# Kernel optimization log

Measured on AMD Instinct MI355X. Metric: run time of the kernel, lower is better.

Reference implementation:

```python
"""Hybrid streaming-encoder block (1 layer): parallel RWKV-7 time mixing and chunked Gated DeltaNet
branches sharing one pre-norm and one combined input projection, merged Griffin-style by per-channel
sigmoid gates, one output projection, then a gated MLP with a causal depthwise conv, final RMSNorm.

Inputs:  x (BATCH, SEQ, D_MODEL) float32 plus per-layer parameters with a leading DEPTH axis.
Output:  (BATCH, SEQ, D_MODEL).
"""
import jax, jax.numpy as jnp
from jax import lax
import numpy as np

D_MODEL = 1024
BATCH = 8
SEQ = 4096
DEPTH = 1

CHUNK = 64
RWKV_HEADS = 8
RWKV_HEAD_DIM = 64
RWKV_WIDTH = RWKV_HEADS * RWKV_HEAD_DIM
DECAY_LORA = 64
ICLR_LORA = 64
GATE_LORA = 128
GDN_HEADS = 4
GDN_HEAD_DIM = 128
GDN_WIDTH = GDN_HEADS * GDN_HEAD_DIM
GDN_CONV = 4
FFN_HIDDEN = 2816
FFN_CONV = 3
NORM_EPS = 1e-6
L2_EPS = 1e-6
RWKV_GN_EPS = 64e-5

RWKV_SHIFT_WIDTH = 3 * RWKV_WIDTH + DECAY_LORA + ICLR_LORA + GATE_LORA
IN_SPLITS = (RWKV_SHIFT_WIDTH, 3 * GDN_WIDTH, GDN_WIDTH, GDN_HEADS, GDN_HEADS, D_MODEL, D_MODEL)
IN_WIDTH = RWKV_SHIFT_WIDTH + 4 * GDN_WIDTH + 2 * GDN_HEADS + 2 * D_MODEL


def _split(t, sizes):
    cuts = [int(c) for c in np.cumsum(sizes)[:-1]]
    return jnp.split(t, cuts, axis=-1)


def rms_norm(t, gain, eps=NORM_EPS):
    tf = t.astype(jnp.float32)
    y = tf * lax.rsqrt(jnp.mean(tf * tf, axis=-1, keepdims=True) + eps)
    return (y * gain.astype(jnp.float32)).astype(t.dtype)


def l2norm(t):
    tf = t.astype(jnp.float32)
    return (tf * lax.rsqrt(jnp.sum(tf * tf, axis=-1, keepdims=True) + L2_EPS)).astype(t.dtype)


def causal_depthwise_conv(t, w):
    width = w.shape[0]
    T = t.shape[1]
    tp = jnp.pad(t, ((0, 0), (width - 1, 0), (0, 0)))
    out = tp[:, 0:T] * w[0]
    for i in range(1, width):
        out = out + tp[:, i:i + T] * w[i]
    return out


def token_shift(t):
    return jnp.pad(t, ((0, 0), (1, 0), (0, 0)))[:, :-1]


def group_norm_heads(y, w, b):
    yf = y.astype(jnp.float32)
    mean = jnp.mean(yf, axis=-1, keepdims=True)
    var = jnp.mean(jnp.square(yf - mean), axis=-1, keepdims=True)
    yn = (yf - mean) * lax.rsqrt(var + RWKV_GN_EPS)
    H, D = y.shape[-2], y.shape[-1]
    return (yn * w.reshape(H, D) + b.reshape(H, D)).astype(y.dtype)


def wkv7_scan(r, w, k, v, a, b):
    dtype = r.dtype
    B, T, H, D = r.shape
    xs = tuple(jnp.moveaxis(t.astype(jnp.float32), 1, 0) for t in (r, w, k, v, a, b))

    def step(S, inp):
        r_t, w_t, k_t, v_t, a_t, b_t = inp
        sa = jnp.einsum('bhvk,bhk->bhv', S, a_t)
        S = S * w_t[:, :, None, :] + sa[..., None] * b_t[:, :, None, :] + v_t[..., None] * k_t[:, :, None, :]
        y = jnp.einsum('bhvk,bhk->bhv', S, r_t)
        return S, y

    S0 = jnp.zeros((B, H, D, D), jnp.float32)
    _, y = lax.scan(step, S0, xs)
    return jnp.moveaxis(y, 0, 1).astype(dtype)


def rwkv7_mix(p, mu, w0, w2, a0, a2, g2, k_k, k_a, r_k, ln_w, ln_b):
    B, T, _ = p.shape
    p = p + (token_shift(p) - p) * mu
    r, k, v, wl, al, gl = _split(p, (RWKV_WIDTH, RWKV_WIDTH, RWKV_WIDTH, DECAY_LORA, ICLR_LORA, GATE_LORA))
    w_log = -jax.nn.softplus(-(w0 + jnp.tanh(wl) @ w2)) - 0.5
    a = jax.nn.sigmoid(a0 + al @ a2)
    g = jax.nn.sigmoid(gl) @ g2

    def heads(t):
        return t.reshape(B, T, RWKV_HEADS, RWKV_HEAD_DIM)

    kk = l2norm(heads(k * k_k))
    k = k * (1 + (a - 1) * k_a)
    r_h, k_h, v_h, a_h = heads(r), heads(k), heads(v), heads(a)
    decay = jnp.exp(-jnp.exp(heads(w_log).astype(jnp.float32)))
    y = wkv7_scan(r_h, decay, k_h, v_h, -kk, kk * a_h)
    y = group_norm_heads(y, ln_w, ln_b)
    y = y + jnp.sum(r_h * k_h * r_k, axis=-1, keepdims=True) * v_h
    return y.reshape(B, T, RWKV_WIDTH) * g


def chunk_gated_delta_rule(q, k, v, g, beta):
    dtype = v.dtype
    B, T, H, Dk = q.shape
    Dv = v.shape[-1]
    N = T // CHUNK

    def to_chunks(t):
        t = t.astype(jnp.float32).reshape((B, N, CHUNK, H) + t.shape[3:])
        return jnp.moveaxis(t, 3, 1)

    q = to_chunks(q) * (Dk ** -0.5)
    k, v, g, beta = to_chunks(k), to_chunks(v), to_chunks(g), to_chunks(beta)
    gc = jnp.cumsum(g, axis=-1)
    causal = jnp.tril(jnp.ones((CHUNK, CHUNK), bool))
    strict = jnp.tril(jnp.ones((CHUNK, CHUNK), bool), -1)
    diff = gc[..., :, None] - gc[..., None, :]
    decay = jnp.where(causal, jnp.exp(jnp.where(causal, diff, 0.0)), 0.0)
    k_beta = k * beta[..., None]
    v_beta = v * beta[..., None]
    Lmat = jnp.where(strict, jnp.einsum('bhncd,bhnsd->bhncs', k_beta, k) * decay, 0.0)
    eye = jnp.eye(CHUNK, dtype=jnp.float32)
    Tinv = lax.linalg.triangular_solve(Lmat + eye, jnp.broadcast_to(eye, Lmat.shape),
                                       left_side=True, lower=True, unit_diagonal=True)
    u = jnp.einsum('bhncs,bhnsd->bhncd', Tinv, v_beta)
    wk = jnp.einsum('bhncs,bhnsd->bhncd', Tinv, k_beta * jnp.exp(gc)[..., None])
    attn = jnp.where(causal, jnp.einsum('bhncd,bhnsd->bhncs', q, k) * decay, 0.0)
    q_dec = q * jnp.exp(gc)[..., None]
    g_last = gc[..., -1]
    k_dec = k * jnp.exp(g_last[..., None] - gc)[..., None]
    xs = (jnp.moveaxis(q_dec, 2, 0), jnp.moveaxis(wk, 2, 0), jnp.moveaxis(u, 2, 0),
          jnp.moveaxis(attn, 2, 0), jnp.moveaxis(k_dec, 2, 0), jnp.moveaxis(g_last, 2, 0))

    def step(S, inp):
        q_n, w_n, u_n, attn_n, k_n, gl_n = inp
        v_new = u_n - jnp.einsum('bhcd,bhde->bhce', w_n, S)
        o = jnp.einsum('bhcd,bhde->bhce', q_n, S) + jnp.einsum('bhcs,bhse->bhce', attn_n, v_new)
        S = S * jnp.exp(gl_n)[..., None, None] + jnp.einsum('bhcd,bhce->bhde', k_n, v_new)
        return S, o

    S0 = jnp.zeros((B, H, Dk, Dv), jnp.float32)
    _, o = lax.scan(step, S0, xs)
    o = jnp.transpose(o, (1, 0, 3, 2, 4)).reshape(B, T, H, Dv)
    return o.astype(dtype)


def gated_deltanet_mix(qkv, z, a_raw, b_raw, conv_w, a_log, dt_bias, norm_w):
    B, T, _ = qkv.shape
    qkv = jax.nn.silu(causal_depthwise_conv(qkv, conv_w))
    q, k, v = _split(qkv, (GDN_WIDTH, GDN_WIDTH, GDN_WIDTH))
    q = l2norm(q.reshape(B, T, GDN_HEADS, GDN_HEAD_DIM))
    k = l2norm(k.reshape(B, T, GDN_HEADS, GDN_HEAD_DIM))
    v = v.reshape(B, T, GDN_HEADS, GDN_HEAD_DIM)
    beta = jax.nn.sigmoid(b_raw)
    g = -jnp.exp(a_log.astype(jnp.float32)) * jax.nn.softplus(a_raw.astype(jnp.float32) + dt_bias.astype(jnp.float32))
    o = chunk_gated_delta_rule(q, k, v, g, beta)
    o = rms_norm(o, norm_w) * jax.nn.silu(z.reshape(B, T, GDN_HEADS, GDN_HEAD_DIM))
    return o.reshape(B, T, GDN_WIDTH)


def setup_inputs(seed: int = 0) -> dict:
    key = jax.random.key(seed)
    ks = jax.random.split(key, 32)
    L = DEPTH

    def nrm(k, shape, scale):
        return jax.random.normal(k, shape, jnp.float32) * scale

    dt = jnp.exp(jax.random.uniform(ks[17], (L, GDN_HEADS), minval=float(np.log(1e-3)), maxval=float(np.log(1e-1))))
    return {
        'x': nrm(ks[0], (BATCH, SEQ, D_MODEL), 1.0),
        'norm1_g': 1.0 + nrm(ks[1], (L, D_MODEL), 0.02),
        'w_in': nrm(ks[2], (L, D_MODEL, IN_WIDTH), D_MODEL ** -0.5),
        'rwkv_mu': jax.random.uniform(ks[3], (L, RWKV_SHIFT_WIDTH)),
        'rwkv_w0': jax.random.uniform(ks[4], (L, RWKV_WIDTH), minval=-6.5, maxval=-1.0),
        'rwkv_w2': nrm(ks[5], (L, DECAY_LORA, RWKV_WIDTH), 0.5 * DECAY_LORA ** -0.5),
        'rwkv_a0': nrm(ks[6], (L, RWKV_WIDTH), 0.1),
        'rwkv_a2': nrm(ks[7], (L, ICLR_LORA, RWKV_WIDTH), 0.5 * ICLR_LORA ** -0.5),
        'rwkv_g2': nrm(ks[8], (L, GATE_LORA, RWKV_WIDTH), GATE_LORA ** -0.5),
        'rwkv_k_k': 0.85 + nrm(ks[9], (L, RWKV_WIDTH), 0.05),
        'rwkv_k_a': 1.0 + nrm(ks[10], (L, RWKV_WIDTH), 0.05),
        'rwkv_r_k': nrm(ks[11], (L, RWKV_HEADS, RWKV_HEAD_DIM), 0.1),
        'rwkv_ln_w': 1.0 + nrm(ks[12], (L, RWKV_WIDTH), 0.02),
        'rwkv_ln_b': nrm(ks[13], (L, RWKV_WIDTH), 0.02),
        'rwkv_proj': nrm(ks[14], (L, RWKV_WIDTH, D_MODEL), RWKV_WIDTH ** -0.5),
        'gdn_conv_w': nrm(ks[15], (L, GDN_CONV, 3 * GDN_WIDTH), GDN_CONV ** -0.5),
        'gdn_a_log': jnp.log(jax.random.uniform(ks[16], (L, GDN_HEADS), minval=1.0, maxval=16.0)),
        'gdn_dt_bias': dt + jnp.log(-jnp.expm1(-dt)),
        'gdn_norm_w': 1.0 + nrm(ks[18], (L, GDN_HEAD_DIM), 0.02),
        'gdn_proj': nrm(ks[19], (L, GDN_WIDTH, D_MODEL), GDN_WIDTH ** -0.5),
        'w_out': nrm(ks[20], (L, D_MODEL, D_MODEL), D_MODEL ** -0.5),
        'norm2_g': 1.0 + nrm(ks[21], (L, D_MODEL), 0.02),
        'ffn_up': nrm(ks[22], (L, D_MODEL, 2 * FFN_HIDDEN), D_MODEL ** -0.5),
        'ffn_conv_w': nrm(ks[23], (L, FFN_CONV, 2 * FFN_HIDDEN), FFN_CONV ** -0.5),
        'ffn_down': nrm(ks[24], (L, FFN_HIDDEN, D_MODEL), FFN_HIDDEN ** -0.5),
        'final_g': 1.0 + nrm(ks[25], (D_MODEL,), 0.02),
    }


def reference(x, norm1_g, w_in, rwkv_mu, rwkv_w0, rwkv_w2, rwkv_a0, rwkv_a2, rwkv_g2, rwkv_k_k,
              rwkv_k_a, rwkv_r_k, rwkv_ln_w, rwkv_ln_b, rwkv_proj, gdn_conv_w, gdn_a_log, gdn_dt_bias,
              gdn_norm_w, gdn_proj, w_out, norm2_g, ffn_up, ffn_conv_w, ffn_down, final_g):
    for l in range(DEPTH):
        u = rms_norm(x, norm1_g[l])
        p = u @ w_in[l]
        p_rwkv, qkv, z, a_raw, b_raw, gate_a, gate_b = _split(p, IN_SPLITS)
        y_a = rwkv7_mix(p_rwkv, rwkv_mu[l], rwkv_w0[l], rwkv_w2[l], rwkv_a0[l], rwkv_a2[l], rwkv_g2[l],
                        rwkv_k_k[l], rwkv_k_a[l], rwkv_r_k[l], rwkv_ln_w[l], rwkv_ln_b[l]) @ rwkv_proj[l]
        y_b = gated_deltanet_mix(qkv, z, a_raw, b_raw, gdn_conv_w[l], gdn_a_log[l], gdn_dt_bias[l],
                                 gdn_norm_w[l]) @ gdn_proj[l]
        mixed = jax.nn.sigmoid(gate_a) * y_a + jax.nn.sigmoid(gate_b) * y_b
        x = x + mixed @ w_out[l]
        h = rms_norm(x, norm2_g[l]) @ ffn_up[l]
        h = causal_depthwise_conv(h, ffn_conv_w[l])
        h_gate, h_up = _split(h, (FFN_HIDDEN, FFN_HIDDEN))
        x = x + (jax.nn.silu(h_gate) * h_up) @ ffn_down[l]
    return rms_norm(x, final_g)
```

## Files before the change

### kernel.hip

```cpp
#include <hip/hip_runtime.h>
#include <hip/hip_cooperative_groups.h>
#include <cstdio>
#include <cstdint>
namespace cg = cooperative_groups;
namespace pg8 {
#define PG8_LAS __attribute__((address_space(3)))
typedef unsigned short bf16_t;
typedef short bf16x8 __attribute__((ext_vector_type(8)));
typedef float f32x4 __attribute__((ext_vector_type(4)));
typedef unsigned u32x4 __attribute__((ext_vector_type(4)));
constexpr int BM = 256, BK = 64, HALF = 128, HTB = HALF * BK * 2  , STAGE_BYTES = 8 * HTB, NXCD = 8, WGM = 8;

__host__ __device__ __forceinline__ int lds_byte(int r, int c) { const int st = (r >> 4) * 2 + (c >> 5), rr = r & 15, cc = c & 31, ob = rr * 64 + cc * 2; return st * 1024 + (ob ^ (((ob >> 9) & 1) << 5)); }
__host__ __device__ __forceinline__ void stage_rc(int b, int& R, int& C) { const int st = b / 1024, sb = b % 1024, swz = sb ^ (((sb >> 9) & 1) << 5); R = (st >> 1) * 16 + swz / 64; C = (st & 1) * 32 + (swz % 64) / 2; }
__host__ __device__ __forceinline__ int perm32(int rho) { const int n = rho >> 4, i = rho & 15; return 8 * (i >> 2) + 4 * n + (i & 3); }

struct Unit { int pm, pn; };
struct Gemm { const bf16_t* A; const bf16_t* Bt; int M, N, K; };

struct StaticOrder {
    int nM, nN, nwg, G, c;
    __host__ __device__ void init(int M, int N, int G_, int c_) { nM = M / BM; nN = N / BM; nwg = nM * nN; G = G_; c = c_; }
    __host__ __device__ bool next(int i, Unit& u) const {
        const long L = (long)i * G + c; if (L >= nwg) return false;
        int wgid = (int)L; { const int q = nwg / NXCD, r = nwg % NXCD, xcd = wgid % NXCD, off = wgid / NXCD; wgid = (xcd < r ? xcd * (q + 1) : r * (q + 1) + (xcd - r) * q) + off; }
        const int nig = WGM * nN, gid = wgid / nig, fm = gid * WGM, gsz = (nM - fm) < WGM ? (nM - fm) : WGM;
        u.pm = fm + ((wgid % nig) % gsz); u.pn = (wgid % nig) / gsz; return true;
    }
    __device__ __forceinline__ void a_ready(const Unit&) const {}
    __device__ __forceinline__ void done(const Unit&) const {}
};

__device__ __forceinline__ unsigned cvt_pk_bf16(float lo, float hi) { unsigned r; asm volatile("v_cvt_pk_bf16_f32 %0, %1, %2" : "=v"(r) : "v"(lo), "v"(hi)); return r; }
typedef float f32x2 __attribute__((ext_vector_type(2)));
template <class Epi, class Sched, bool ALIGN_EPI = false, bool SP2 = false>
__device__ __forceinline__ void gemm_phase(PG8_LAS unsigned char* lds, const Gemm g, const Sched& S, const Epi& E) {
    const int tid = threadIdx.x, wid = __builtin_amdgcn_readfirstlane(tid >> 6), lane = tid & 63, wr = wid >> 2, wc = wid & 3, fr = lane & 15, fq = lane >> 4;
    const int K = g.K, nt = K / BK;
    unsigned voffA[2], voffB[2];
#pragma unroll
    for (int i = 0; i < 2; ++i) { int R, C; stage_rc(tid * 16 + i * 8192, R, C); const int Rb = Epi::PERM ? ((R & ~31) + perm32(R & 31)) : R;
        voffA[i] = (unsigned)(R * K + C) * 2u; voffB[i] = (unsigned)(Rb * K + C) * 2u; }
    const size_t kstep = (size_t)(BK * 2);
    const size_t hstep = (size_t)HALF * K * 2;
    const size_t tstep = 2 * hstep;
    const unsigned ldsw = (unsigned)wid * 1024u;
    const int aoff = lds_byte(wr * 64 + fr, fq * 8), boff = lds_byte(wc * 32 + fr, fq * 8);
#define PG8_SA(b, h) (((b) * 2 + (h)) * HTB)
#define PG8_SB(b, h) ((4 + (b) * 2 + (h)) * HTB)
#define PG8_STAGE(bufoff, gbase, voff) do { _Pragma("unroll") for (int _i = 0; _i < 2; ++_i) \
        __builtin_amdgcn_global_load_lds((const unsigned*)((const char*)(gbase) + (voff)[_i]), (PG8_LAS unsigned*)(lds + (bufoff) + ldsw + _i * 8192), 16, 0, 0); } while (0)
#define PG8_LDA(dst, b, h) do { _Pragma("unroll") for (int m = 0; m < 4; ++m) _Pragma("unroll") for (int k = 0; k < 2; ++k) dst[m][k] = *(const PG8_LAS bf16x8*)(lds + PG8_SA(b, h) + aoff + m * 2048 + k * 1024); } while (0)
#define PG8_LDB(dst, b, h) do { _Pragma("unroll") for (int n = 0; n < 2; ++n) _Pragma("unroll") for (int k = 0; k < 2; ++k) dst[n][k] = *(const PG8_LAS bf16x8*)(lds + PG8_SB(b, h) + boff + n * 2048 + k * 1024); } while (0)
#define PG8_MMA(ai, bj, At, Bt) do { __builtin_amdgcn_s_setprio(1); _Pragma("unroll") for (int m = 0; m < 4; ++m) _Pragma("unroll") for (int n = 0; n < 2; ++n) _Pragma("unroll") for (int k = 0; k < 2; ++k) \
        acc[ai][bj][m][n] = __builtin_amdgcn_mfma_f32_16x16x32_bf16(Bt[n][k], At[m][k], acc[ai][bj][m][n], 0, 0, 0); __builtin_amdgcn_s_setprio(0); } while (0)
#define PG8_WAIT_V(n) asm volatile("s_waitcnt vmcnt(" #n ")" ::: "memory")
#define PG8_WAIT_L(n) asm volatile("s_waitcnt lgkmcnt(" #n ")" ::: "memory")
#define PG8_BAR __builtin_amdgcn_s_barrier()
#define PG8_SCHED __builtin_amdgcn_sched_barrier(0)
    Unit cur, nxt; int ui = 0;
    if (!S.next(0, cur)) return;
    f32x4 acc[2][2][4][2];
#pragma unroll
    for (int a = 0; a < 2; ++a)
#pragma unroll
        for (int b = 0; b < 2; ++b)
#pragma unroll
            for (int m = 0; m < 4; ++m)
#pragma unroll
                for (int n = 0; n < 2; ++n) acc[a][b][m][n] = (f32x4){0.f, 0.f, 0.f, 0.f};
    bf16x8 At[4][2], B0[2][2], B1[2][2];
    const char* cA = (const char*)g.A + (size_t)cur.pm * tstep; const char* cB = (const char*)g.Bt + (size_t)cur.pn * tstep;
    S.a_ready(cur);
    if constexpr (SP2) {
        PG8_STAGE(PG8_SB(0, 0), cB, voffB); PG8_STAGE(PG8_SB(0, 1), cB + hstep, voffB); PG8_STAGE(PG8_SA(0, 0), cA, voffA); PG8_STAGE(PG8_SA(0, 1), cA + hstep, voffA);
        if (wr == 1) PG8_BAR;
        PG8_WAIT_V(2); PG8_BAR;
        PG8_STAGE(PG8_SB(1, 0), cB + kstep, voffB); PG8_STAGE(PG8_SA(1, 0), cA + kstep, voffA); PG8_STAGE(PG8_SB(1, 1), cB + hstep + kstep, voffB);
        PG8_WAIT_V(6); PG8_BAR;
    } else {
        PG8_STAGE(PG8_SB(0, 0), cB, voffB); PG8_STAGE(PG8_SA(0, 0), cA, voffA); PG8_STAGE(PG8_SB(0, 1), cB + hstep, voffB); PG8_STAGE(PG8_SA(0, 1), cA + hstep, voffA);
        if (wr == 1) PG8_BAR;
        PG8_WAIT_V(4); PG8_BAR;
        PG8_STAGE(PG8_SB(1, 0), cB + kstep, voffB); PG8_STAGE(PG8_SA(1, 0), cA + kstep, voffA); PG8_STAGE(PG8_SB(1, 1), cB + hstep + kstep, voffB);
        PG8_WAIT_V(6); PG8_BAR;
    }
    for (;;) {
        const bool has_next = S.next(ui + 1, nxt);
        const char* nA = has_next ? (const char*)g.A + (size_t)nxt.pm * tstep : cA; const char* nB = has_next ? (const char*)g.Bt + (size_t)nxt.pn * tstep : cB;
        for (int t = 0; t < nt; t += 2) {
            const bool last = (t == nt - 2);
            const char* a1 = cA + (size_t)(t + 1) * kstep;
            const char* a2 = last ? nA : cA + (size_t)(t + 2) * kstep; const char* b2 = last ? nB : cB + (size_t)(t + 2) * kstep;
            const char* a3 = a2 + kstep; const char* b3 = b2 + kstep;
            if (last && has_next) S.a_ready(nxt);
            if constexpr (SP2) {
            PG8_LDB(B0, 0, 0); PG8_LDB(B1, 0, 1); PG8_SCHED; PG8_LDA(At, 0, 0); PG8_STAGE(PG8_SA(1, 1), a1 + hstep, voffA);
            PG8_WAIT_V(8); PG8_WAIT_L(0); PG8_BAR; PG8_MMA(0, 0, At, B0); PG8_MMA(0, 1, At, B1); PG8_BAR; PG8_SCHED;
            PG8_LDA(At, 0, 1); PG8_STAGE(PG8_SB(0, 0), b2, voffB); PG8_STAGE(PG8_SB(0, 1), b2 + hstep, voffB); PG8_STAGE(PG8_SA(0, 0), a2, voffA);
            PG8_WAIT_V(8); PG8_WAIT_L(0); PG8_BAR; PG8_MMA(1, 0, At, B0); PG8_MMA(1, 1, At, B1); PG8_BAR; PG8_SCHED;
            PG8_LDB(B0, 1, 0); PG8_LDB(B1, 1, 1); PG8_SCHED; PG8_LDA(At, 1, 0); PG8_STAGE(PG8_SA(0, 1), a2 + hstep, voffA);
            PG8_WAIT_V(8); PG8_WAIT_L(0); PG8_BAR; PG8_MMA(0, 0, At, B0); PG8_MMA(0, 1, At, B1); PG8_BAR; PG8_SCHED;
            PG8_LDA(At, 1, 1); PG8_STAGE(PG8_SB(1, 0), b3, voffB); PG8_STAGE(PG8_SB(1, 1), b3 + hstep, voffB); PG8_STAGE(PG8_SA(1, 0), a3, voffA);
            PG8_WAIT_V(8); PG8_WAIT_L(0); PG8_BAR; PG8_MMA(1, 0, At, B0); PG8_MMA(1, 1, At, B1); PG8_BAR; PG8_SCHED;
            } else {
            PG8_LDB(B0, 0, 0); PG8_SCHED; PG8_LDA(At, 0, 0); PG8_STAGE(PG8_SA(1, 1), a1 + hstep, voffA);
            PG8_WAIT_L(8); PG8_BAR; PG8_WAIT_L(0); PG8_MMA(0, 0, At, B0); PG8_BAR; PG8_SCHED;
            PG8_LDB(B1, 0, 1); PG8_STAGE(PG8_SB(0, 0), b2, voffB);
            PG8_BAR; PG8_WAIT_L(0); PG8_MMA(0, 1, At, B1); PG8_BAR;
            PG8_LDA(At, 0, 1); PG8_STAGE(PG8_SA(0, 0), a2, voffA);
            PG8_BAR; PG8_WAIT_L(0); PG8_MMA(1, 0, At, B0); PG8_BAR; PG8_SCHED;
            PG8_STAGE(PG8_SB(0, 1), b2 + hstep, voffB);
            PG8_WAIT_V(6); PG8_BAR; PG8_MMA(1, 1, At, B1); PG8_BAR;
            PG8_LDB(B0, 1, 0); PG8_SCHED; PG8_LDA(At, 1, 0); PG8_STAGE(PG8_SA(0, 1), a2 + hstep, voffA);
            PG8_WAIT_L(8); PG8_BAR; PG8_WAIT_L(0); PG8_MMA(0, 0, At, B0); PG8_BAR; PG8_SCHED;
            PG8_LDB(B1, 1, 1); PG8_STAGE(PG8_SB(1, 0), b3, voffB);
            PG8_BAR; PG8_WAIT_L(0); PG8_MMA(0, 1, At, B1); PG8_BAR;
            PG8_LDA(At, 1, 1); PG8_STAGE(PG8_SA(1, 0), a3, voffA);
            PG8_BAR; PG8_WAIT_L(0); PG8_MMA(1, 0, At, B0); PG8_BAR; PG8_SCHED;
            PG8_STAGE(PG8_SB(1, 1), b3 + hstep, voffB);
            PG8_WAIT_V(6); PG8_BAR; PG8_MMA(1, 1, At, B1); PG8_BAR;
            }
        }
        if constexpr (ALIGN_EPI) { if (wr == 0) PG8_BAR; }
        if constexpr (!Epi::AFTER_DRAIN) { E(acc, cur, wr, wc, fr, fq); S.done(cur); }
        if (!has_next) break;
#pragma unroll
        for (int a = 0; a < 2; ++a)
#pragma unroll
            for (int b = 0; b < 2; ++b)
#pragma unroll
                for (int m = 0; m < 4; ++m)
#pragma unroll
                    for (int n = 0; n < 2; ++n) acc[a][b][m][n] = (f32x4){0.f, 0.f, 0.f, 0.f};
        cur = nxt; cA = nA; cB = nB; ++ui;
        if constexpr (ALIGN_EPI) { if (wr == 1) PG8_BAR; }
    }
    PG8_WAIT_V(0);
    if constexpr (!ALIGN_EPI) { if (wr == 0) PG8_BAR; }
    PG8_BAR;
    if constexpr (Epi::AFTER_DRAIN) { E.fused(acc, cur, wr, wc, fr, fq, lds, wid, lane); S.done(cur); }
#undef PG8_SA
#undef PG8_SB
#undef PG8_STAGE
#undef PG8_LDA
#undef PG8_LDB
#undef PG8_MMA
#undef PG8_WAIT_V
#undef PG8_WAIT_L
#undef PG8_BAR
#undef PG8_SCHED
}
}

#define LAS __attribute__((address_space(3)))
typedef unsigned short bf16;
typedef unsigned u32x4 __attribute__((ext_vector_type(4)));
typedef unsigned u32x2 __attribute__((ext_vector_type(2)));
typedef float f32x4 __attribute__((ext_vector_type(4)));
typedef float f32x2 __attribute__((ext_vector_type(2)));

constexpr int NWAVES = 8;
constexpr int M_TOK = 32768, TSEQ = 4096, DM = 1024;
constexpr int NP1 = 5888;
constexpr int FFH = 2816, FF2 = 5632;
constexpr size_t MiB = 1u << 20;
constexpr size_t WS_CTL = 0, CTL_ZERO_BYTES = 1 * MiB;
constexpr size_t CTL_RS2 = 256 * 1024, CTL_RS3 = 384 * 1024;
constexpr size_t WS_WIN = 1 * MiB, WS_WPROJ = 13 * MiB, WS_WOUT = 15 * MiB, WS_WLORA = 17 * MiB;
constexpr size_t WS_PG = 18 * MiB, WS_PZ = 146 * MiB, WS_PQ = 178 * MiB, WS_XN = 274 * MiB;
constexpr size_t WS_GV = 338 * MiB, WS_R = 370 * MiB, WS_K = 402 * MiB, WS_V = 434 * MiB, WS_KK = 466 * MiB;
constexpr size_t WS_ALPHA = 498 * MiB, WS_BETA = 499 * MiB;
constexpr size_t WS_BP = 178 * MiB, WS_G = 210 * MiB, WS_WUP = 242 * MiB, WS_WDN = 253 * MiB;
constexpr size_t WS_GQ = 274 * MiB, WS_GK = 306 * MiB;
constexpr size_t WS_YAB = 274 * MiB, WS_MIX = 370 * MiB, WS_X2B = 434 * MiB;
constexpr size_t WS_H = 18 * MiB, WS_ACT = 274 * MiB;
constexpr size_t WS_NEED = 512 * MiB;
constexpr size_t DO_PR = 0, DO_ALORA = 112 * MiB, DO_DEC = 0, DO_Y = 64 * MiB, DO_O = 96 * MiB;

constexpr int LDS_BYTES = 147456;
#ifndef PHMASK
#define PHMASK 0xFFFFu
#endif

__device__ __forceinline__ float bf_lo(unsigned u) { return __uint_as_float(u << 16); }
__device__ __forceinline__ float bf_hi(unsigned u) { return __uint_as_float(u & 0xffff0000u); }
__device__ __forceinline__ unsigned pk2(float lo, float hi) { return pg8::cvt_pk_bf16(lo, hi); }
__device__ __forceinline__ void unpack8(const u32x4 u, float (&f)[8]) {
    f[0] = bf_lo(u.x); f[1] = bf_hi(u.x); f[2] = bf_lo(u.y); f[3] = bf_hi(u.y); f[4] = bf_lo(u.z); f[5] = bf_hi(u.z); f[6] = bf_lo(u.w); f[7] = bf_hi(u.w);
}
__device__ __forceinline__ u32x4 pack8(const float (&f)[8]) { u32x4 o; o.x = pk2(f[0], f[1]); o.y = pk2(f[2], f[3]); o.z = pk2(f[4], f[5]); o.w = pk2(f[6], f[7]); return o; }
__device__ __forceinline__ float sigmoidf_(float x) { return __builtin_amdgcn_rcpf(1.0f + __expf(-x)); }
__device__ __forceinline__ float siluf_(float x) { return x * sigmoidf_(x); }
#define LDS_WAIT() asm volatile("s_waitcnt lgkmcnt(0)" ::: "memory")
#define WG_BAR() do { asm volatile("s_waitcnt lgkmcnt(0)" ::: "memory"); __builtin_amdgcn_s_barrier(); asm volatile("" ::: "memory"); } while (0)

template <int CTRL> __device__ __forceinline__ float dppf(float x) {
    return __int_as_float(__builtin_amdgcn_update_dpp(0, __float_as_int(x), CTRL, 0xF, 0xF, true));
}
__device__ __forceinline__ float red16(float x) { x += dppf<0xB1>(x); x += dppf<0x4E>(x); x += dppf<0x141>(x); x += dppf<0x140>(x); return x; }
__device__ __forceinline__ float red8(float x) { x += dppf<0xB1>(x); x += dppf<0x4E>(x); x += dppf<0x141>(x); return x; }
__device__ __forceinline__ float wave_sum(float v) {
#pragma unroll
    for (int o = 1; o < 64; o <<= 1) v += __shfl_xor(v, o);
    return v;
}

#define GAS __attribute__((address_space(1)))
#define XB_TMO      128
#define XB_XCNT(j)  (256  + 64 * (j))
#define XB_XSUB(j)  (1280 + 64 * (j))
#define XB_XGEN(j)  (2304 + 64 * (j))
#define XB_TOP      3328
#define XB_TOPGEN   3392
#define XCD_BAR_WORDS 3456
#define XB_SPIN_CAP (1u << 18)

__device__ __forceinline__ unsigned xb_ld(unsigned* p)              { return __hip_atomic_load(p, __ATOMIC_RELAXED, __HIP_MEMORY_SCOPE_AGENT); }
__device__ __forceinline__ unsigned xb_add(unsigned* p, unsigned v) { return __hip_atomic_fetch_add(p, v, __ATOMIC_RELAXED, __HIP_MEMORY_SCOPE_AGENT); }
__device__ __forceinline__ unsigned xb_xcc_id() { return (unsigned)__builtin_amdgcn_s_getreg((3 << 11) | 20) & 0xFu; }
#define XB_SPIN(cond, bar) do { unsigned _sp = 0; while (cond) { __builtin_amdgcn_s_sleep(1); \
    if ((++_sp & 255u) == 0u) { if (xb_ld(&(bar)[XB_TMO])) break; if (_sp > XB_SPIN_CAP) { atomicAdd(&(bar)[XB_TMO], 1u); break; } } } } while (0)

struct XcdBarrier {
    unsigned* bar; unsigned x;
    volatile LAS unsigned* st;
};

__device__ __forceinline__ XcdBarrier xcd_barrier_post(unsigned* bar, volatile LAS unsigned* st) {
    XcdBarrier b; b.bar = bar; b.x = xb_xcc_id(); b.st = st;
    if (threadIdx.x == 0) (void)xb_add(&bar[XB_XCNT(b.x)], 1u);
    return b;
}
__device__ __forceinline__ void xcd_barrier_complete(unsigned* bar, unsigned x, unsigned& nloc, unsigned& nx) {
    const unsigned G = gridDim.x * gridDim.y * gridDim.z;
    unsigned sum, cnt, mine, sp = 0u;
    for (;;) {
        sum = 0u; cnt = 0u; mine = 0u;
#pragma unroll
        for (unsigned j = 0; j < 16; ++j) { const unsigned c = xb_ld(&bar[XB_XCNT(j)]); sum += c; cnt += (c > 0u) ? 1u : 0u; mine = (j == x) ? c : mine; }
        if (sum == G) break;
        __builtin_amdgcn_s_sleep(1);
        if ((++sp & 255u) == 0u) { if (xb_ld(&bar[XB_TMO])) break; if (sp > XB_SPIN_CAP) { atomicAdd(&bar[XB_TMO], 1u); break; } }
    }
    nloc = mine > 0u ? mine : 1u; nx = cnt > 0u ? cnt : 1u;
}

__device__ __forceinline__ void xcd_barrier(const XcdBarrier& b) {
    asm volatile("s_waitcnt vmcnt(0)" ::: "memory");
    __syncthreads();
    if (threadIdx.x == 0) {
        unsigned* bar = b.bar;
        __builtin_amdgcn_s_waitcnt(0);
        unsigned nloc = b.st[0], nx = b.st[1];
        const unsigned old = xb_add(&bar[XB_XSUB(b.x)], 1u);
        const unsigned gen = old / nloc;
        if (old + 1u == (gen + 1u) * nloc) {
            __builtin_amdgcn_fence(__ATOMIC_RELEASE, "agent");
            asm volatile("s_waitcnt vmcnt(0)" ::: "memory");
            const unsigned og = xb_add(&bar[XB_TOP], 1u);
            const unsigned tg = og / nx;
            if (og + 1u == (tg + 1u) * nx) xb_add(&bar[XB_TOPGEN], 1u);
            else XB_SPIN(xb_ld(&bar[XB_TOPGEN]) == tg, bar);
            __builtin_amdgcn_fence(__ATOMIC_ACQUIRE, "agent");
            xb_add(&bar[XB_XGEN(b.x)], 1u);
            asm volatile("s_waitcnt vmcnt(0)" ::: "memory");
        } else {
            XB_SPIN(xb_ld(&bar[XB_XGEN(b.x)]) == gen, bar);
            __builtin_amdgcn_fence(__ATOMIC_ACQUIRE, "agent");
            asm volatile("s_waitcnt vmcnt(0)" ::: "memory");
        }
    }
    __syncthreads();
}

__device__ __forceinline__ void tr_item(const float* __restrict__ W, int ldw, int src_col, int k0, bf16* __restrict__ WT, int ldk, int dst_row,
                                        const float* __restrict__ gain, LAS float* scr, int lane) {
#pragma unroll 8
    for (int i = 0; i < 32; ++i) { const int kk = 2 * i + (lane >> 5); float g = gain ? gain[k0 + kk] : 1.0f;
        scr[kk * 33 + (lane & 31)] = W[(size_t)(k0 + kk) * ldw + src_col + (lane & 31)] * g; }
    LDS_WAIT(); asm volatile("" ::: "memory");
    const int c = lane & 7;
#pragma unroll
    for (int j = 0; j < 4; ++j) { const int n = (lane >> 3) + 8 * j; const LAS float* s = scr + (8 * c) * 33 + n;
        u32x4 o; o.x = pk2(s[0 * 33], s[1 * 33]); o.y = pk2(s[2 * 33], s[3 * 33]); o.z = pk2(s[4 * 33], s[5 * 33]); o.w = pk2(s[6 * 33], s[7 * 33]);
        *(u32x4*)(WT + (size_t)(dst_row + n) * ldk + k0 + 8 * c) = o; }
    LDS_WAIT(); asm volatile("" ::: "memory");
}

struct EpiP1 {
    static constexpr bool PERM = true, AFTER_DRAIN = false;
    bf16 *PR, *PQ, *PZ, *PG;
    __device__ __forceinline__ void operator()(const pg8::f32x4 (&acc)[2][2][4][2], const pg8::Unit& u, int wr, int wc, int fr, int fq) const {
        bf16* base; int ld, ct; const int pn = u.pn;
        if (pn < 7) { base = PR; ld = 1792; ct = pn; } else if (pn < 13) { base = PQ; ld = 1536; ct = pn - 7; } else if (pn < 15) { base = PZ; ld = 512; ct = pn - 13; } else { base = PG; ld = 2048; ct = pn - 15; }
        const int row0 = u.pm * 256 + wr * 64 + fr, col0 = ct * 256 + wc * 32 + 8 * fq;
#pragma unroll
        for (int ai = 0; ai < 2; ++ai)
#pragma unroll
            for (int m = 0; m < 4; ++m) { bf16* rowp = base + (size_t)(row0 + ai * 128 + m * 16) * ld + col0;
#pragma unroll
                for (int bj = 0; bj < 2; ++bj) { const pg8::f32x4 v0 = acc[ai][bj][m][0], v1 = acc[ai][bj][m][1];
                    u32x4 w; w.x = pk2(v0[0], v0[1]); w.y = pk2(v0[2], v0[3]); w.z = pk2(v1[0], v1[1]); w.w = pk2(v1[2], v1[3]);
                    *(u32x4*)(rowp + bj * 128) = w; } }
    }
};
struct EpiP3 {
    static constexpr bool PERM = true, AFTER_DRAIN = false;
    float* DEC; bf16* K; const bf16* KK; bf16* BP; bf16* G; const float *w0, *a0, *k_a;
    __device__ __forceinline__ void operator()(const pg8::f32x4 (&acc)[2][2][4][2], const pg8::Unit& u, int wr, int wc, int fr, int fq) const {
        const int grp = u.pn >> 1;
        const int row0 = u.pm * 256 + wr * 64 + fr, col0 = (u.pn & 1) * 256 + wc * 32 + 8 * fq;
#pragma unroll
        for (int ai = 0; ai < 2; ++ai)
#pragma unroll
            for (int m = 0; m < 4; ++m) {
#pragma unroll
                for (int bj = 0; bj < 2; ++bj) {
                    const int col = col0 + bj * 128;
                    const size_t off = (size_t)(row0 + ai * 128 + m * 16) * 512 + col;
                    const pg8::f32x4 v0 = acc[ai][bj][m][0], v1 = acc[ai][bj][m][1];
                    float v[8] = {v0[0], v0[1], v0[2], v0[3], v1[0], v1[1], v1[2], v1[3]};
                    if (grp == 0) {
                        const f32x4 pa = *(const f32x4*)(w0 + col), pb = *(const f32x4*)(w0 + col + 4);
                        const float p0[8] = {pa[0], pa[1], pa[2], pa[3], pb[0], pb[1], pb[2], pb[3]};
                        float d[8];
#pragma unroll
                        for (int e = 0; e < 8; ++e) d[e] = __expf(-0.60653065971f * sigmoidf_(p0[e] + v[e]));
                        *(f32x4*)(DEC + off) = (f32x4){d[0], d[1], d[2], d[3]}; *(f32x4*)(DEC + off + 4) = (f32x4){d[4], d[5], d[6], d[7]};
                    } else if (grp == 1) {
                        const f32x4 pa = *(const f32x4*)(a0 + col), pb = *(const f32x4*)(a0 + col + 4), pc = *(const f32x4*)(k_a + col), pd = *(const f32x4*)(k_a + col + 4);
                        const float p0[8] = {pa[0], pa[1], pa[2], pa[3], pb[0], pb[1], pb[2], pb[3]}, p1[8] = {pc[0], pc[1], pc[2], pc[3], pd[0], pd[1], pd[2], pd[3]};
                        float kr[8], kkv[8], kp[8], bp[8];
                        unpack8(*(const u32x4*)(K + off), kr); unpack8(*(const u32x4*)(KK + off), kkv);
#pragma unroll
                        for (int e = 0; e < 8; ++e) { const float a = sigmoidf_(p0[e] + v[e]); kp[e] = kr[e] * (1.0f + (a - 1.0f) * p1[e]); bp[e] = kkv[e] * a; }
                        *(u32x4*)(K + off) = pack8(kp); *(u32x4*)(BP + off) = pack8(bp);
                    } else {
                        *(u32x4*)(G + off) = pack8(v);
                    }
                    asm volatile("" ::: "memory");
                }
            }
    }
};
struct EpiP6 {
    static constexpr bool PERM = true, AFTER_DRAIN = false;
    const bf16* PG; bf16* MIX;
    __device__ __forceinline__ void operator()(const pg8::f32x4 (&acc)[2][2][4][2], const pg8::Unit& u, int wr, int wc, int fr, int fq) const {
        const int which = u.pm >= 128 ? 1 : 0, pm = u.pm - 128 * which, pn = u.pn - 4 * which;
        const int row0 = pm * 256 + wr * 64 + fr, col0 = pn * 256 + wc * 32 + 8 * fq;
#pragma unroll
        for (int ai = 0; ai < 2; ++ai)
#pragma unroll
            for (int m = 0; m < 4; ++m) { const size_t r = (size_t)(row0 + ai * 128 + m * 16);
#pragma unroll
                for (int bj = 0; bj < 2; ++bj) { const int col = col0 + bj * 128;
                    const pg8::f32x4 v0 = acc[ai][bj][m][0], v1 = acc[ai][bj][m][1];
                    float v[8] = {v0[0], v0[1], v0[2], v0[3], v1[0], v1[1], v1[2], v1[3]}, g[8];
                    unpack8(*(const u32x4*)(PG + r * 2048 + which * 1024 + col), g);
#pragma unroll
                    for (int e = 0; e < 8; ++e) v[e] *= sigmoidf_(g[e]);
                    if (which) { float pv[8]; unpack8(*(const u32x4*)(MIX + r * 1024 + col), pv);
#pragma unroll
                        for (int e = 0; e < 8; ++e) v[e] += pv[e]; }
                    *(u32x4*)(MIX + r * 1024 + col) = pack8(v); } asm volatile("" ::: "memory"); }
    }
};
struct EpiRes {
    static constexpr bool PERM = true, AFTER_DRAIN = false;
    const float* BASE; float* OUT; bf16* OUTB; float* RSACC; int row_off;
    __device__ __forceinline__ void operator()(const pg8::f32x4 (&acc)[2][2][4][2], const pg8::Unit& u, int wr, int wc, int fr, int fq) const {
        const int row0 = row_off + u.pm * 256 + wr * 64 + fr, col0 = u.pn * 256 + wc * 32 + 8 * fq;
#pragma unroll
        for (int ai = 0; ai < 2; ++ai)
#pragma unroll
            for (int m = 0; m < 4; ++m) { const size_t r = (size_t)(row0 + ai * 128 + m * 16); float ss = 0.f;
#pragma unroll
                for (int bj = 0; bj < 2; ++bj) { const size_t off = r * 1024 + col0 + bj * 128;
                    const f32x4 b0 = *(const f32x4*)(BASE + off), b1 = *(const f32x4*)(BASE + off + 4);
                    const pg8::f32x4 v0 = acc[ai][bj][m][0], v1 = acc[ai][bj][m][1];
                    float v[8] = {v0[0] + b0[0], v0[1] + b0[1], v0[2] + b0[2], v0[3] + b0[3], v1[0] + b1[0], v1[1] + b1[1], v1[2] + b1[2], v1[3] + b1[3]};
#pragma unroll
                    for (int e = 0; e < 8; ++e) ss += v[e] * v[e];
                    *(f32x4*)(OUT + off) = (f32x4){v[0], v[1], v[2], v[3]}; *(f32x4*)(OUT + off + 4) = (f32x4){v[4], v[5], v[6], v[7]};
                    if (OUTB) *(u32x4*)(OUTB + off) = pack8(v); }
                ss += __shfl_xor(ss, 16); ss += __shfl_xor(ss, 32);
                if (fq == 0) atomicAdd(RSACC + r, ss); asm volatile("" ::: "memory"); }
    }
};
struct EpiP8 {
    static constexpr bool PERM = true, AFTER_DRAIN = false;
    bf16* H; const float* RSACC; int row_off;
    __device__ __forceinline__ void operator()(const pg8::f32x4 (&acc)[2][2][4][2], const pg8::Unit& u, int wr, int wc, int fr, int fq) const {
        const int row0 = u.pm * 256 + wr * 64 + fr, col0 = u.pn * 256 + wc * 32 + 8 * fq;
#pragma unroll
        for (int ai = 0; ai < 2; ++ai)
#pragma unroll
            for (int m = 0; m < 4; ++m) { const int r = row0 + ai * 128 + m * 16; const float rs = __frsqrt_rn(RSACC[row_off + r] * (1.0f / 1024.0f) + 1e-6f);
#pragma unroll
                for (int bj = 0; bj < 2; ++bj) { const pg8::f32x4 v0 = acc[ai][bj][m][0] * rs, v1 = acc[ai][bj][m][1] * rs;
                    u32x4 w; w.x = pk2(v0[0], v0[1]); w.y = pk2(v0[2], v0[3]); w.z = pk2(v1[0], v1[1]); w.w = pk2(v1[2], v1[3]);
                    *(u32x4*)(H + (size_t)r * FF2 + col0 + bj * 128) = w; } asm volatile("" ::: "memory"); }
    }
};
struct PairOrder {
    pg8::StaticOrder base;
    __device__ void init(int G, int c) { base.init(M_TOK, 1024, G, c); }
    __device__ bool next(int i, pg8::Unit& u) const { pg8::Unit b; if (!base.next(i >> 1, b)) return false; const int w = i & 1; u.pm = b.pm + 128 * w; u.pn = b.pn + 4 * w; return true; }
    __device__ __forceinline__ void a_ready(const pg8::Unit&) const {}
    __device__ __forceinline__ void done(const pg8::Unit&) const {}
};

constexpr int TS = 16;
constexpr int RW_STEP = 336, RW_BUF = TS * RW_STEP;
constexpr int GD_STEP = 276, GD_BUF = TS * GD_STEP;
constexpr int GD_LDS_OFF = 2 * RW_BUF;

__device__ __forceinline__ void rwkv_scan(LAS float* lds, const bf16* __restrict__ R, const bf16* __restrict__ Kp, const bf16* __restrict__ KK, const bf16* __restrict__ BP,
                                          const float* __restrict__ DEC, const bf16* __restrict__ V, bf16* __restrict__ Y, int tid, int lane, int wave) {
    const int pair = blockIdx.x >> 2, s = blockIdx.x & 3, b = pair >> 3, h = pair & 7;
    const size_t mrow0 = (size_t)b * TSEQ; const int colh = h * 64; const int i = tid;
    const int a_arr = i >> 7, a_step = (i & 127) >> 3, a_seg = i & 7;
    const bf16* srcA0 = (a_arr == 0 ? R : Kp) + (mrow0 + a_step) * 512 + colh + a_seg * 8;
    const bf16* srcA1 = (a_arr == 0 ? KK : BP) + (mrow0 + a_step) * 512 + colh + a_seg * 8;
    const int d_step = i >> 4, d_seg = i & 15;
    const float* srcD = DEC + (mrow0 + d_step) * 512 + colh + d_seg * 4;
    const int v_step = (i >> 1) & 15, v_seg = i & 1;
    const bf16* srcV = V + (mrow0 + v_step) * 512 + colh + 16 * s + v_seg * 8;
    const int dA0 = a_step * RW_STEP + (a_arr == 0 ? 0 : 128) + a_seg * 8;
    const int dA1 = a_step * RW_STEP + (a_arr == 0 ? 192 : 256) + a_seg * 8;
    const float sg1 = a_arr == 0 ? -1.0f : 1.0f;
    const int dD = d_step * RW_STEP + 64 + d_seg * 4, dV = v_step * RW_STEP + 320 + v_seg * 8;
    const int kq = lane & 15, rl = wave * 4 + (lane >> 4);
    float S0 = 0.f, S1 = 0.f, S2 = 0.f, S3 = 0.f;
    u32x4 gA0, gA1, gV; f32x4 gD;
    gV = (u32x4){0u, 0u, 0u, 0u};
    constexpr size_t CH = (size_t)TS * 512;
#define RW_LOAD(c) do { gA0 = *(const u32x4*)(srcA0 + (size_t)(c) * CH); gA1 = *(const u32x4*)(srcA1 + (size_t)(c) * CH); gD = *(const f32x4*)(srcD + (size_t)(c) * CH); \
        if (i < 32) gV = *(const u32x4*)(srcV + (size_t)(c) * CH); } while (0)
#define RW_WRITE(B) do { float f[8]; unpack8(gA0, f); *(LAS f32x4*)((B) + dA0) = (f32x4){f[0], f[1], f[2], f[3]}; *(LAS f32x4*)((B) + dA0 + 4) = (f32x4){f[4], f[5], f[6], f[7]}; \
        unpack8(gA1, f); *(LAS f32x4*)((B) + dA1) = (f32x4){f[0] * sg1, f[1] * sg1, f[2] * sg1, f[3] * sg1}; *(LAS f32x4*)((B) + dA1 + 4) = (f32x4){f[4] * sg1, f[5] * sg1, f[6] * sg1, f[7] * sg1}; \
        *(LAS f32x4*)((B) + dD) = gD; \
        if (i < 32) { unpack8(gV, f); *(LAS f32x4*)((B) + dV) = (f32x4){f[0], f[1], f[2], f[3]}; *(LAS f32x4*)((B) + dV + 4) = (f32x4){f[4], f[5], f[6], f[7]}; } } while (0)
    RW_LOAD(0); RW_WRITE(lds); WG_BAR();
    constexpr int NCH = TSEQ / TS;
    for (int c = 0; c < NCH; ++c) {
        if (c + 1 < NCH) RW_LOAD(c + 1);
        const LAS float* B = lds + (c & 1) * RW_BUF;
        float ykeep = 0.f;
#pragma unroll
        for (int st = 0; st < TS; ++st) {
            const LAS float* P = B + st * RW_STEP;
            const f32x4 rr = *(const LAS f32x4*)(P + kq * 4), ww = *(const LAS f32x4*)(P + 64 + kq * 4), kk = *(const LAS f32x4*)(P + 128 + kq * 4),
                        aa = *(const LAS f32x4*)(P + 192 + kq * 4), bb = *(const LAS f32x4*)(P + 256 + kq * 4);
            const float vv = P[320 + rl];
            float sa = S0 * aa[0] + S1 * aa[1] + S2 * aa[2] + S3 * aa[3];
            const float t0 = S0 * ww[0] + vv * kk[0], t1 = S1 * ww[1] + vv * kk[1], t2 = S2 * ww[2] + vv * kk[2], t3 = S3 * ww[3] + vv * kk[3];
            sa = red16(sa);
            S0 = sa * bb[0] + t0; S1 = sa * bb[1] + t1; S2 = sa * bb[2] + t2; S3 = sa * bb[3] + t3;
            float y = S0 * rr[0] + S1 * rr[1] + S2 * rr[2] + S3 * rr[3];
            y = red16(y);
            ykeep = (kq == st) ? y : ykeep;
        }
        { const unsigned short yb = (unsigned short)(pk2(ykeep, 0.f) & 0xffffu); Y[(mrow0 + (size_t)c * TS + kq) * 512 + colh + 16 * s + rl] = yb; }
        if (c + 1 < NCH) { LAS float* Bn = lds + ((c + 1) & 1) * RW_BUF; RW_WRITE(Bn); }
        WG_BAR();
    }
#undef RW_LOAD
#undef RW_WRITE
}

__device__ __forceinline__ void gdn_scan(LAS float* lds, const bf16* __restrict__ GQ, const bf16* __restrict__ GK, const bf16* __restrict__ GV,
                                         const float* __restrict__ ALPHA, const float* __restrict__ BETA, bf16* __restrict__ O, int tid, int lane, int wave) {
    const int pair = blockIdx.x >> 3, s = blockIdx.x & 7, b = pair >> 2, h = pair & 3;
    const size_t mrow0 = (size_t)b * TSEQ; const int colh = h * 128; const int i = tid - 256;
    const int q_step = i >> 4, q_seg = i & 15;
    const bf16* srcQ = GQ + (mrow0 + q_step) * 512 + colh + q_seg * 8;
    const bf16* srcK = GK + (mrow0 + q_step) * 512 + colh + q_seg * 8;
    const int v_step = (i >> 1) & 15, v_seg = i & 1;
    const bf16* srcV = GV + (mrow0 + v_step) * 512 + colh + 16 * s + v_seg * 8;
    const float* srcBv = BETA + (mrow0 + v_step) * 4 + h;
    const int s_step = i & 15;
    const float* srcAl = ALPHA + (mrow0 + s_step) * 4 + h; const float* srcBe = BETA + (mrow0 + s_step) * 4 + h;
    const int dQ = q_step * GD_STEP + q_seg * 8, dK = dQ + 128, dV = v_step * GD_STEP + 256 + v_seg * 8, dS = s_step * GD_STEP + 272;
    const int kq = lane & 15, rl = (wave - 4) * 4 + (lane >> 4);
    float S[8];
#pragma unroll
    for (int e = 0; e < 8; ++e) S[e] = 0.f;
    u32x4 gQ, gK, gV; float gBv = 0.f, gAl = 0.f, gBe = 0.f;
    gV = (u32x4){0u, 0u, 0u, 0u};
    constexpr size_t CH = (size_t)TS * 512; constexpr size_t CH4 = (size_t)TS * 4;
#define GD_LOAD(c) do { gQ = *(const u32x4*)(srcQ + (size_t)(c) * CH); gK = *(const u32x4*)(srcK + (size_t)(c) * CH); \
        if (i < 32) { gV = *(const u32x4*)(srcV + (size_t)(c) * CH); gBv = srcBv[(size_t)(c) * CH4]; } \
        else if (i < 48) { gAl = srcAl[(size_t)(c) * CH4]; gBe = srcBe[(size_t)(c) * CH4]; } } while (0)
#define GD_WRITE(B) do { float f[8]; unpack8(gQ, f); *(LAS f32x4*)((B) + dQ) = (f32x4){f[0], f[1], f[2], f[3]}; *(LAS f32x4*)((B) + dQ + 4) = (f32x4){f[4], f[5], f[6], f[7]}; \
        unpack8(gK, f); *(LAS f32x4*)((B) + dK) = (f32x4){f[0], f[1], f[2], f[3]}; *(LAS f32x4*)((B) + dK + 4) = (f32x4){f[4], f[5], f[6], f[7]}; \
        if (i < 32) { unpack8(gV, f); *(LAS f32x4*)((B) + dV) = (f32x4){f[0] * gBv, f[1] * gBv, f[2] * gBv, f[3] * gBv}; *(LAS f32x4*)((B) + dV + 4) = (f32x4){f[4] * gBv, f[5] * gBv, f[6] * gBv, f[7] * gBv}; } \
        else if (i < 48) { *(LAS f32x2*)((B) + dS) = (f32x2){gAl * gBe, gAl}; } } while (0)
    LAS float* base = lds + GD_LDS_OFF;
    GD_LOAD(0); GD_WRITE(base); WG_BAR();
    constexpr int NCH = TSEQ / TS;
    for (int c = 0; c < NCH; ++c) {
        if (c + 1 < NCH) GD_LOAD(c + 1);
        const LAS float* B = base + (c & 1) * GD_BUF;
        float okeep = 0.f;
#pragma unroll
        for (int st = 0; st < TS; ++st) {
            const LAS float* P = B + st * GD_STEP;
            const f32x4 q0 = *(const LAS f32x4*)(P + kq * 4), q1 = *(const LAS f32x4*)(P + 64 + kq * 4), k0 = *(const LAS f32x4*)(P + 128 + kq * 4), k1 = *(const LAS f32x4*)(P + 192 + kq * 4);
            const float bv = P[256 + rl]; const f32x2 sc = *(const LAS f32x2*)(P + 272);
            float sa = S[0] * k0[0] + S[1] * k0[1] + S[2] * k0[2] + S[3] * k0[3] + S[4] * k1[0] + S[5] * k1[1] + S[6] * k1[2] + S[7] * k1[3];
            float T[8];
#pragma unroll
            for (int e = 0; e < 8; ++e) T[e] = S[e] * sc[1];
            sa = red16(sa);
            const float cc = bv - sc[0] * sa;
            S[0] = T[0] + cc * k0[0]; S[1] = T[1] + cc * k0[1]; S[2] = T[2] + cc * k0[2]; S[3] = T[3] + cc * k0[3];
            S[4] = T[4] + cc * k1[0]; S[5] = T[5] + cc * k1[1]; S[6] = T[6] + cc * k1[2]; S[7] = T[7] + cc * k1[3];
            float o = S[0] * q0[0] + S[1] * q0[1] + S[2] * q0[2] + S[3] * q0[3] + S[4] * q1[0] + S[5] * q1[1] + S[6] * q1[2] + S[7] * q1[3];
            o = red16(o);
            okeep = (kq == st) ? o : okeep;
        }
        { const unsigned short ob = (unsigned short)(pk2(okeep, 0.f) & 0xffffu); O[(mrow0 + (size_t)c * TS + kq) * 512 + colh + 16 * s + rl] = ob; }
        if (c + 1 < NCH) { LAS float* Bn = base + ((c + 1) & 1) * GD_BUF; GD_WRITE(Bn); }
        WG_BAR();
    }
#undef GD_LOAD
#undef GD_WRITE
}

struct Args { const float* in[26]; float* out; unsigned char* ws; int never; int pad; };
enum { I_X = 0, I_N1G, I_WIN, I_MU, I_W0, I_W2, I_A0, I_A2, I_G2, I_KK, I_KA, I_RK, I_LNW, I_LNB, I_RPROJ, I_GCONV, I_ALOG, I_DTB, I_GNW, I_GPROJ, I_WOUT, I_N2G, I_FUP, I_FCONV, I_FDN, I_FING };

__global__ void __launch_bounds__(NWAVES * 64, 2) hybrid_fwd(Args args) {
    extern __shared__ __attribute__((aligned(16))) unsigned char lds_raw[];
    cg::grid_group grid = cg::this_grid();
    LAS unsigned char* lds = (LAS unsigned char*)lds_raw;
    const int tid = threadIdx.x, lane = tid & 63, wave = __builtin_amdgcn_readfirstlane(tid >> 6);
    const int G = gridDim.x, bx = blockIdx.x;
    const int gw = bx * NWAVES + wave, NGW = G * NWAVES;
    unsigned char* ws_top = args.ws; unsigned char* dob_top = (unsigned char*)args.out;
#define DECL_PTRS() \
    GAS unsigned char* wsg = (GAS unsigned char*)ws_top; GAS unsigned char* dobg = (GAS unsigned char*)dob_top; asm volatile("" : "+s"(wsg), "+s"(dobg)); \
    unsigned char* ws = (unsigned char*)wsg; unsigned char* dob = (unsigned char*)dobg; \
    const float* x = args.in[I_X]; \
    bf16* WIN_T = (bf16*)(ws + WS_WIN); bf16* WPROJ_T = (bf16*)(ws + WS_WPROJ); bf16* WOUT_T = (bf16*)(ws + WS_WOUT); bf16* WLORA_T = (bf16*)(ws + WS_WLORA); \
    bf16* WUP_T = (bf16*)(ws + WS_WUP); bf16* WDN_T = (bf16*)(ws + WS_WDN); \
    bf16* XN = (bf16*)(ws + WS_XN); bf16* PR = (bf16*)(dob + DO_PR); bf16* PQ = (bf16*)(ws + WS_PQ); bf16* PZ = (bf16*)(ws + WS_PZ); bf16* PG = (bf16*)(ws + WS_PG); \
    bf16* Rb = (bf16*)(ws + WS_R); bf16* Kb = (bf16*)(ws + WS_K); bf16* Vb = (bf16*)(ws + WS_V); bf16* KKb = (bf16*)(ws + WS_KK); bf16* ALORA = (bf16*)(dob + DO_ALORA); \
    bf16* GQ = (bf16*)(ws + WS_GQ); bf16* GK = (bf16*)(ws + WS_GK); bf16* GV = (bf16*)(ws + WS_GV); \
    float* ALPHA = (float*)(ws + WS_ALPHA); float* BETA = (float*)(ws + WS_BETA); \
    float* DEC = (float*)(dob + DO_DEC); bf16* BPb = (bf16*)(ws + WS_BP); bf16* Gb = (bf16*)(ws + WS_G); \
    bf16* Yb = (bf16*)(dob + DO_Y); bf16* Ob = (bf16*)(dob + DO_O); \
    bf16* YAB = (bf16*)(ws + WS_YAB); bf16* MIX = (bf16*)(ws + WS_MIX); bf16* X2B = (bf16*)(ws + WS_X2B); \
    bf16* Hh = (bf16*)(ws + WS_H); bf16* ACT = (bf16*)(ws + WS_ACT); \
    float* RS2 = (float*)(ws + CTL_RS2); float* RS3 = (float*)(ws + CTL_RS3); \
    float* X2 = (float*)dob;
    if (tid < 64) ((LAS unsigned*)(lds + 131072))[tid] = 0u;
    __syncthreads();
    XcdBarrier bar = xcd_barrier_post((unsigned*)(ws_top + 16384), (volatile LAS unsigned*)(lds + 131072 + 64));
    if (tid == 0) { unsigned nloc, nx; xcd_barrier_complete(bar.bar, bar.x, nloc, nx); bar.st[0] = nloc; bar.st[1] = nx; }
    __syncthreads();
#ifdef USE_CG
#define GRID_BAR() do { __syncthreads(); grid.sync(); } while (0)
#else
#define GRID_BAR() xcd_barrier(bar)
#endif

    if (PHMASK & (1u << 0)) {
        DECL_PTRS();
        LAS float* scr = (LAS float*)(lds + wave * 8448);
        LAS float* WAB = (LAS float*)(lds + 73728);
        const float* w_in = args.in[I_WIN]; const float* g1 = args.in[I_N1G];
        for (int e = tid; e < 8192; e += 512) { const int k = e >> 3, j = e & 7; WAB[e] = g1[k] * w_in[(size_t)k * 5896 + 3840 + j]; }
        constexpr int IT_A = 16 * 120, IT_B = 16 * 64, IT_P = 8 * 32, IT_O = 16 * 32, NIT = IT_A + IT_B + 2 * IT_P + IT_O;
        for (int it = gw; it < NIT; it += NGW) {
            int r = it;
            if (r < IT_A) { const int kb = r / 120, nb = r % 120; tr_item(w_in, 5896, 32 * nb, 64 * kb, WIN_T, 1024, 32 * nb, g1, scr, lane); continue; } r -= IT_A;
            if (r < IT_B) { const int kb = r / 64, nb = r % 64; tr_item(w_in, 5896, 3848 + 32 * nb, 64 * kb, WIN_T, 1024, 3840 + 32 * nb, g1, scr, lane); continue; } r -= IT_B;
            if (r < IT_P) { const int kb = r / 32, nb = r % 32; tr_item(args.in[I_RPROJ], 1024, 32 * nb, 64 * kb, WPROJ_T, 512, 32 * nb, nullptr, scr, lane); continue; } r -= IT_P;
            if (r < IT_P) { const int kb = r / 32, nb = r % 32; tr_item(args.in[I_GPROJ], 1024, 32 * nb, 64 * kb, WPROJ_T, 512, 1024 + 32 * nb, nullptr, scr, lane); continue; } r -= IT_P;
            { const int kb = r / 32, nb = r % 32; tr_item(args.in[I_WOUT], 1024, 32 * nb, 64 * kb, WOUT_T, 1024, 32 * nb, nullptr, scr, lane); }
        }
        for (int e = bx * 512 + tid; e < 1536 * 256; e += G * 512) {
            const int n = e >> 8, k = e & 255, grp = n >> 9, c = n & 511; float v = 0.f;
            if (grp == 0 && k < 64) v = args.in[I_W2][k * 512 + c];
            else if (grp == 1 && k >= 64 && k < 128) v = args.in[I_A2][(k - 64) * 512 + c];
            else if (grp == 2 && k >= 128) v = args.in[I_G2][(k - 128) * 512 + c];
            WLORA_T[e] = (bf16)(pk2(v, 0.f) & 0xffffu);
        }
        __syncthreads();
        const float* a_log = args.in[I_ALOG]; const float* dtb = args.in[I_DTB];
        for (int m = gw; m < M_TOK; m += NGW) {
            const f32x4* xr = (const f32x4*)(x + (size_t)m * DM) + lane;
            f32x4 v[4]; float ss = 0.f;
#pragma unroll
            for (int j = 0; j < 4; ++j) { v[j] = xr[64 * j]; ss += (v[j][0] * v[j][0] + v[j][1] * v[j][1]) + (v[j][2] * v[j][2] + v[j][3] * v[j][3]); }
            const float rs = __frsqrt_rn(wave_sum(ss) * (1.0f / DM) + 1e-6f);
            float ab[8];
#pragma unroll
            for (int q = 0; q < 8; ++q) ab[q] = 0.f;
            unsigned long long* o8 = (unsigned long long*)(XN + (size_t)m * DM) + lane;
#pragma unroll
            for (int j = 0; j < 4; ++j) {
#pragma unroll
                for (int e = 0; e < 4; ++e) { const int k = 4 * lane + 256 * j + e; const f32x4 wa = *(const LAS f32x4*)(WAB + k * 8), wb = *(const LAS f32x4*)(WAB + k * 8 + 4); const float xv = v[j][e];
                    ab[0] += xv * wa[0]; ab[1] += xv * wa[1]; ab[2] += xv * wa[2]; ab[3] += xv * wa[3]; ab[4] += xv * wb[0]; ab[5] += xv * wb[1]; ab[6] += xv * wb[2]; ab[7] += xv * wb[3]; }
                o8[64 * j] = (unsigned long long)pk2(v[j][0] * rs, v[j][1] * rs) | ((unsigned long long)pk2(v[j][2] * rs, v[j][3] * rs) << 32);
            }
#pragma unroll
            for (int q = 0; q < 8; ++q) ab[q] = wave_sum(ab[q]) * rs;
            if (lane < 4) {
                const float araw = lane == 0 ? ab[0] : lane == 1 ? ab[1] : lane == 2 ? ab[2] : ab[3];
                const float braw = lane == 0 ? ab[4] : lane == 1 ? ab[5] : lane == 2 ? ab[6] : ab[7];
                const float z = araw + dtb[lane]; const float sp = z > 20.f ? z : log1pf(__expf(z));
                const float gg = -__expf(a_log[lane]) * sp;
                ALPHA[(size_t)m * 4 + lane] = __expf(gg); BETA[(size_t)m * 4 + lane] = sigmoidf_(braw);
            }
        }
    }
    GRID_BAR();
    if (PHMASK & (1u << 1)) {
        DECL_PTRS();
        int kq_ = DM; asm volatile("" : "+s"(kq_));
        pg8::Gemm g{XN, WIN_T, M_TOK, NP1, kq_}; pg8::StaticOrder S; S.init(M_TOK, NP1, G, bx);
        EpiP1 E{PR, PQ, PZ, PG};
        pg8::gemm_phase<EpiP1, pg8::StaticOrder, true, true>(lds, g, S, E);
    }
    GRID_BAR();
    if (PHMASK & (1u << 2)) {
        DECL_PTRS();
        const float* mu = args.in[I_MU]; const float* k_k = args.in[I_KK]; const float* cw = args.in[I_GCONV];
        constexpr int NITEM = (M_TOK / 16) * 7;
        for (int it = gw; it < NITEM; it += NGW) {
            const int part = it % 7, run = it / 7; const size_t m0 = (size_t)run * 16; const bool bstart = (m0 % TSEQ) == 0;
            if (part < 3) {
                const int c = part * 512 + 8 * lane; float mu8[8], kk8[8], prev[8];
                u32x4 raw[16];
                { const bf16* pl = PR + m0 * 1792 + c; asm volatile("" : "+v"(pl));
#pragma unroll
                for (int i = 0; i < 16; ++i) raw[i] = *(const u32x4*)(pl + i * 1792); }
#pragma unroll
                for (int e = 0; e < 8; ++e) { mu8[e] = mu[c + e]; kk8[e] = part == 1 ? k_k[8 * lane + e] : 0.f; prev[e] = 0.f; }
                if (!bstart) unpack8(*(const u32x4*)(PR + (m0 - 1) * 1792 + c), prev);
                bf16* dst = (part == 0 ? Rb : part == 1 ? Kb : Vb) + m0 * 512 + 8 * lane; bf16* dkk = KKb + m0 * 512 + 8 * lane; asm volatile("" : "+v"(dst), "+v"(dkk));
#pragma unroll
                for (int i = 0; i < 16; ++i) { float cur[8], ps[8]; unpack8(raw[i], cur);
#pragma unroll
                    for (int e = 0; e < 8; ++e) { ps[e] = cur[e] + (prev[e] - cur[e]) * mu8[e]; prev[e] = cur[e]; }
                    *(u32x4*)(dst + i * 512) = pack8(ps);
                    if (part == 1) { float kv[8], ss = 0.f;
#pragma unroll
                        for (int e = 0; e < 8; ++e) { kv[e] = ps[e] * kk8[e]; ss += kv[e] * kv[e]; }
                        ss = red8(ss); const float rn = __frsqrt_rn(ss + 1e-6f);
#pragma unroll
                        for (int e = 0; e < 8; ++e) kv[e] *= rn;
                        *(u32x4*)(dkk + i * 512) = pack8(kv); } }
            } else if (part == 3) {
                const int c = 1536 + 4 * lane; float mu4[4], prev[4] = {0.f, 0.f, 0.f, 0.f};
                u32x2 raw[16];
                { const bf16* pl = PR + m0 * 1792 + c; asm volatile("" : "+v"(pl));
#pragma unroll
                for (int i = 0; i < 16; ++i) raw[i] = *(const u32x2*)(pl + i * 1792); }
#pragma unroll
                for (int e = 0; e < 4; ++e) mu4[e] = mu[c + e];
                if (!bstart) { const u32x2 u = *(const u32x2*)(PR + (m0 - 1) * 1792 + c); prev[0] = bf_lo(u.x); prev[1] = bf_hi(u.x); prev[2] = bf_lo(u.y); prev[3] = bf_hi(u.y); }
                bf16* dal = ALORA + m0 * 256 + 4 * lane; asm volatile("" : "+v"(dal));
#pragma unroll
                for (int i = 0; i < 16; ++i) { const u32x2 u = raw[i];
                    float cur[4] = {bf_lo(u.x), bf_hi(u.x), bf_lo(u.y), bf_hi(u.y)}, o[4];
#pragma unroll
                    for (int e = 0; e < 4; ++e) { const float ps = cur[e] + (prev[e] - cur[e]) * mu4[e]; prev[e] = cur[e];
                        const float xc = fminf(fmaxf(ps, -15.f), 15.f); const float t = __expf(2.f * xc); const float th = (t - 1.f) * __builtin_amdgcn_rcpf(t + 1.f);
                        const float sg = sigmoidf_(ps);
                        o[e] = lane < 16 ? th : (lane < 32 ? ps : sg); }
                    u32x2 w; w.x = pk2(o[0], o[1]); w.y = pk2(o[2], o[3]); *(u32x2*)(dal + i * 256) = w; }
            } else {
                const int pp = part - 4, c = pp * 512 + 8 * lane; float w0[8], w1[8], w2[8], w3[8], x3[8], x2[8], x1[8];
                u32x4 raw[16];
                { const bf16* pl = PQ + m0 * 1536 + c; asm volatile("" : "+v"(pl));
#pragma unroll
                for (int i = 0; i < 16; ++i) raw[i] = *(const u32x4*)(pl + i * 1536); }
#pragma unroll
                for (int e = 0; e < 8; ++e) { w0[e] = cw[c + e]; w1[e] = cw[1536 + c + e]; w2[e] = cw[3072 + c + e]; w3[e] = cw[4608 + c + e]; x3[e] = 0.f; x2[e] = 0.f; x1[e] = 0.f; }
                if (!bstart) { unpack8(*(const u32x4*)(PQ + (m0 - 3) * 1536 + c), x3); unpack8(*(const u32x4*)(PQ + (m0 - 2) * 1536 + c), x2); unpack8(*(const u32x4*)(PQ + (m0 - 1) * 1536 + c), x1); }
                bf16* dst = (pp == 0 ? GQ : pp == 1 ? GK : GV) + m0 * 512 + 8 * lane; asm volatile("" : "+v"(dst));
#pragma unroll
                for (int i = 0; i < 16; ++i) { float x0[8], sv[8], ss = 0.f; unpack8(raw[i], x0);
#pragma unroll
                    for (int e = 0; e < 8; ++e) { const float a = w0[e] * x3[e] + w1[e] * x2[e] + w2[e] * x1[e] + w3[e] * x0[e]; sv[e] = siluf_(a); ss += sv[e] * sv[e]; x3[e] = x2[e]; x2[e] = x1[e]; x1[e] = x0[e]; }
                    if (pp < 2) { ss = red16(ss); const float rn = __frsqrt_rn(ss + 1e-6f) * (pp == 0 ? 0.08838834764831845f : 1.0f);
#pragma unroll
                        for (int e = 0; e < 8; ++e) sv[e] *= rn; }
                    *(u32x4*)(dst + i * 512) = pack8(sv); }
            }
        }
    }
    GRID_BAR();
    if (PHMASK & (1u << 3)) {
        DECL_PTRS();
        int kl = 256; asm volatile("" : "+s"(kl));
        pg8::Gemm g{ALORA, WLORA_T, M_TOK, 1536, kl}; pg8::StaticOrder S; S.init(M_TOK, 1536, G, bx);
        EpiP3 E{DEC, Kb, KKb, BPb, Gb, args.in[I_W0], args.in[I_A0], args.in[I_KA]};
        pg8::gemm_phase<EpiP3, pg8::StaticOrder, true, true>(lds, g, S, E);
    }
    GRID_BAR();
    if (PHMASK & (1u << 4)) {
        DECL_PTRS();
        if (wave < 4) rwkv_scan((LAS float*)lds, Rb, Kb, KKb, BPb, DEC, Vb, Yb, tid, lane, wave);
        else gdn_scan((LAS float*)lds, GQ, GK, GV, ALPHA, BETA, Ob, tid, lane, wave);
    }
    GRID_BAR();
    if (PHMASK & (1u << 5)) {
        DECL_PTRS();
        LAS float* scr = (LAS float*)(lds + wave * 8448);
        constexpr int IT_U = 16 * 176, IT_D = 44 * 32;
        for (int it = gw; it < IT_U + IT_D; it += NGW) {
            if (it < IT_U) { const int kb = it / 176, nb = it % 176; const int n0 = 32 * nb; const int hn = n0 < FFH ? n0 : n0 - FFH;
                const int drow = 256 * (hn / 128) + (hn % 128) + (n0 < FFH ? 0 : 128);
                tr_item(args.in[I_FUP], FF2, n0, 64 * kb, WUP_T, 1024, drow, args.in[I_N2G], scr, lane); }
            else { const int r = it - IT_U; const int kb = r / 32, nb = r % 32; tr_item(args.in[I_FDN], 1024, 32 * nb, 64 * kb, WDN_T, FFH, 32 * nb, nullptr, scr, lane); }
        }
        const float* ln_w = args.in[I_LNW]; const float* ln_b = args.in[I_LNB]; const float* r_k = args.in[I_RK]; const float* gnw = args.in[I_GNW];
        const int c = 8 * lane; float lw[8], lb[8], rk[8], nw[8];
#pragma unroll
        for (int e = 0; e < 8; ++e) { lw[e] = ln_w[c + e]; lb[e] = ln_b[c + e]; rk[e] = r_k[c + e]; nw[e] = gnw[(c + e) & 127]; }
        for (int m = gw; m < M_TOK; m += NGW) {
            const size_t off = (size_t)m * 512 + c;
            float y[8], r[8], k[8], v[8], g[8], o[8];
            unpack8(*(const u32x4*)(Yb + off), y); unpack8(*(const u32x4*)(Rb + off), r); unpack8(*(const u32x4*)(Kb + off), k); unpack8(*(const u32x4*)(Vb + off), v); unpack8(*(const u32x4*)(Gb + off), g);
            float s = 0.f, bon = 0.f;
#pragma unroll
            for (int e = 0; e < 8; ++e) { s += y[e]; bon += r[e] * k[e] * rk[e]; }
            s = red8(s); bon = red8(bon); const float mean = s * (1.0f / 64.0f); float q = 0.f;
#pragma unroll
            for (int e = 0; e < 8; ++e) { y[e] -= mean; q += y[e] * y[e]; }
            q = red8(q); const float rstd = __frsqrt_rn(q * (1.0f / 64.0f) + 64e-5f);
#pragma unroll
            for (int e = 0; e < 8; ++e) o[e] = ((y[e] * rstd) * lw[e] + lb[e] + bon * v[e]) * g[e];
            *(u32x4*)(YAB + off) = pack8(o);
            float ov[8], z[8]; unpack8(*(const u32x4*)(Ob + off), ov); unpack8(*(const u32x4*)(PZ + off), z);
            float ms = 0.f;
#pragma unroll
            for (int e = 0; e < 8; ++e) ms += ov[e] * ov[e];
            ms = red16(ms); const float rn = __frsqrt_rn(ms * (1.0f / 128.0f) + 1e-6f);
#pragma unroll
            for (int e = 0; e < 8; ++e) o[e] = ov[e] * rn * nw[e] * siluf_(z[e]);
            *(u32x4*)(YAB + (size_t)M_TOK * 512 + off) = pack8(o);
        }
    }
    GRID_BAR();
    if (PHMASK & (1u << 6)) {
        DECL_PTRS();
        int kq_ = 512; asm volatile("" : "+s"(kq_));
        pg8::Gemm g{YAB, WPROJ_T, 2 * M_TOK, 2048, kq_}; PairOrder S; S.init(G, bx);
        EpiP6 E{PG, MIX};
        pg8::gemm_phase<EpiP6, PairOrder, true, true>(lds, g, S, E);
    }
    GRID_BAR();
    if (PHMASK & (1u << 7)) {
        DECL_PTRS();
        int kq_ = 1024; asm volatile("" : "+s"(kq_));
        pg8::Gemm g{MIX, WOUT_T, M_TOK, 1024, kq_}; pg8::StaticOrder S; S.init(M_TOK, 1024, G, bx);
        EpiRes E{x, X2, X2B, RS2, 0};
        pg8::gemm_phase<EpiRes, pg8::StaticOrder, true, true>(lds, g, S, E);
    }
    GRID_BAR();
#pragma unroll 1
    for (int hh = 0; hh < 2; ++hh) {
        const int roff = hh * 16384;
        if (PHMASK & (1u << 8)) {
        DECL_PTRS();
            int kq_ = 1024; asm volatile("" : "+s"(kq_));
        pg8::Gemm g{X2B + (size_t)roff * 1024, WUP_T, 16384, FF2, kq_}; pg8::StaticOrder S; S.init(16384, FF2, G, bx);
            EpiP8 E{Hh, RS2, roff};
            pg8::gemm_phase<EpiP8, pg8::StaticOrder, true, true>(lds, g, S, E);
        }
        GRID_BAR();
            if (PHMASK & (1u << 9)) {
        DECL_PTRS();
            const float* fcw = args.in[I_FCONV];
            constexpr int NITEM = (16384 / 16) * 6;
            for (int it = gw; it < NITEM; it += NGW) {
                const int q = it % 6, run = it / 6; const int L = lane + 64 * q; if (L >= 352) continue;
                const int hu = 8 * L, j = L >> 4, cg_ = 256 * j + 8 * (L & 15), cu_ = cg_ + 128;
                float wg0[8], wg1[8], wg2[8], wu0[8], wu1[8], wu2[8], g1[8], g2[8], u1[8], u2[8];
#pragma unroll
                for (int e = 0; e < 8; ++e) { wg0[e] = fcw[hu + e]; wg1[e] = fcw[FF2 + hu + e]; wg2[e] = fcw[2 * FF2 + hu + e];
                    wu0[e] = fcw[FFH + hu + e]; wu1[e] = fcw[FF2 + FFH + hu + e]; wu2[e] = fcw[2 * FF2 + FFH + hu + e]; g1[e] = 0.f; g2[e] = 0.f; u1[e] = 0.f; u2[e] = 0.f; }
                const size_t l0 = (size_t)run * 16; const bool bstart = ((roff + l0) % TSEQ) == 0;
                if (!bstart) { unpack8(*(const u32x4*)(Hh + (l0 - 2) * FF2 + cg_), g2); unpack8(*(const u32x4*)(Hh + (l0 - 1) * FF2 + cg_), g1);
                               unpack8(*(const u32x4*)(Hh + (l0 - 2) * FF2 + cu_), u2); unpack8(*(const u32x4*)(Hh + (l0 - 1) * FF2 + cu_), u1); }
#pragma unroll
                for (int hb = 0; hb < 2; ++hb) {
                    u32x4 rg[8], ru[8];
                    const bf16* ph = Hh + (l0 + hb * 8) * FF2 + cg_; bf16* pa = ACT + (l0 + hb * 8) * FFH + hu; asm volatile("" : "+v"(ph), "+v"(pa));
#pragma unroll
                    for (int i = 0; i < 8; ++i) { rg[i] = *(const u32x4*)(ph + i * FF2); ru[i] = *(const u32x4*)(ph + i * FF2 + 128); }
#pragma unroll
                    for (int i = 0; i < 8; ++i) { float g0[8], u0[8], o[8];
                        unpack8(rg[i], g0); unpack8(ru[i], u0);
#pragma unroll
                        for (int e = 0; e < 8; ++e) { const float cgv = wg0[e] * g2[e] + wg1[e] * g1[e] + wg2[e] * g0[e]; const float cuv = wu0[e] * u2[e] + wu1[e] * u1[e] + wu2[e] * u0[e];
                            o[e] = siluf_(cgv) * cuv; g2[e] = g1[e]; g1[e] = g0[e]; u2[e] = u1[e]; u1[e] = u0[e]; }
                        *(u32x4*)(pa + i * FFH) = pack8(o); }
                }
            }
        }
        GRID_BAR();
            if (PHMASK & (1u << 10)) {
        DECL_PTRS();
            int kq_ = FFH; asm volatile("" : "+s"(kq_));
        pg8::Gemm g{ACT, WDN_T, 16384, 1024, kq_}; pg8::StaticOrder S; S.init(16384, 1024, G, bx);
            EpiRes E{X2, X2, nullptr, RS3, roff};
            pg8::gemm_phase<EpiRes, pg8::StaticOrder, true, true>(lds, g, S, E);
        }
        GRID_BAR();
        }
    if (PHMASK & (1u << 11)) {
        DECL_PTRS();
        const float* fg = args.in[I_FING];
        f32x4 gv[4];
#pragma unroll
        for (int j = 0; j < 4; ++j) gv[j] = *((const f32x4*)fg + lane + 64 * j);
        for (int m = gw; m < M_TOK; m += 4 * NGW) {
            f32x4 v[4][4]; float rs[4];
#pragma unroll
            for (int q = 0; q < 4; ++q) { const int mm = m + q * NGW; rs[q] = RS3[mm];
#pragma unroll
                for (int j = 0; j < 4; ++j) v[q][j] = *((const f32x4*)(X2 + (size_t)mm * DM) + lane + 64 * j); }
#pragma unroll
            for (int q = 0; q < 4; ++q) { const int mm = m + q * NGW; const float r_ = __frsqrt_rn(rs[q] * (1.0f / DM) + 1e-6f);
#pragma unroll
                for (int j = 0; j < 4; ++j) *((f32x4*)(X2 + (size_t)mm * DM) + lane + 64 * j) = v[q][j] * r_ * gv[j]; }
        }
    }
    if (args.never) grid.sync();
}

extern "C" void kernel_launch(void* const* d_in, const int* in_sizes, int n_in, void* d_out, int out_size, void* d_ws, size_t ws_size, hipStream_t stream) {
    static int grid = 0;
    if (grid == 0) {
        if (n_in != 26 || in_sizes[0] != M_TOK * DM || out_size != M_TOK * DM || ws_size < WS_NEED) {
            fprintf(stderr, "kernel_launch: unexpected problem (n_in %d, in0 %d, out %d, ws %zu); nothing launched\n", n_in, n_in > 0 ? in_sizes[0] : -1, out_size, ws_size); grid = -1; return; }
        int dev = 0, cus = 0, per_cu = 0;
        hipGetDevice(&dev); hipDeviceGetAttribute(&cus, hipDeviceAttributeMultiprocessorCount, dev);
        hipFuncSetAttribute((const void*)hybrid_fwd, hipFuncAttributeMaxDynamicSharedMemorySize, LDS_BYTES);
        hipOccupancyMaxActiveBlocksPerMultiprocessor(&per_cu, (const void*)hybrid_fwd, NWAVES * 64, LDS_BYTES);
        (void)hipGetLastError();
        if (per_cu < 1) per_cu = 1;
        grid = cus;
        if (grid != 256) fprintf(stderr, "kernel_launch: %d CUs (expected 256)\n", grid);
    }
    if (grid < 0) return;
    hipMemsetAsync((char*)d_ws + WS_CTL, 0, CTL_ZERO_BYTES, stream);
    Args a{};
    for (int i = 0; i < 26; ++i) a.in[i] = (const float*)d_in[i];
    a.out = (float*)d_out; a.ws = (unsigned char*)d_ws; a.never = 0; a.pad = 0;
    void* kargs[] = {&a};
    hipError_t e = hipLaunchCooperativeKernel((const void*)hybrid_fwd, dim3(grid), dim3(NWAVES * 64), kargs, LDS_BYTES, stream);
    if (e != hipSuccess) fprintf(stderr, "cooperative launch failed: %s (grid %d)\n", hipGetErrorString(e), grid);
}
```

Before: 2.623 ms.

## Software-pipeline RWKV/GDN scan LDS loads, use packed FMA, remap blocks per XCD

Both recurrent scans now prefetch per-step operands from LDS two steps ahead into a small ring of registers. The output dot product for step t is deferred into step t+1 so its reduction overlaps the next state update. State math uses packed two-wide float FMAs. Block-to-(batch,head) mapping is permuted so blocks sharing a pair land on the same XCD, and debug knobs (DUPMASK, SHADOW) are added for phase timing. The changes raise register pressure and add sched barriers that may restrict the compiler.

```diff
diff --git a/kernel.hip b/kernel.hip
--- a/kernel.hip
+++ b/kernel.hip
@@ -35,7 +35,8 @@
 typedef float f32x2 __attribute__((ext_vector_type(2)));
 template <class Epi, class Sched, bool ALIGN_EPI = false, bool SP2 = false>
 __device__ __forceinline__ void gemm_phase(PG8_LAS unsigned char* lds, const Gemm g, const Sched& S, const Epi& E) {
-    const int tid = threadIdx.x, wid = __builtin_amdgcn_readfirstlane(tid >> 6), lane = tid & 63, wr = wid >> 2, wc = wid & 3, fr = lane & 15, fq = lane >> 4;
+    int tid_l = threadIdx.x; asm volatile("" : "+v"(tid_l));
+    const int tid = tid_l, wid = __builtin_amdgcn_readfirstlane(tid >> 6), lane = tid & 63, wr = wid >> 2, wc = wid & 3, fr = lane & 15, fq = lane >> 4;
     const int K = g.K, nt = K / BK;
     unsigned voffA[2], voffB[2];
 #pragma unroll
@@ -182,6 +183,9 @@
 #ifndef PHMASK
 #define PHMASK 0xFFFFu
 #endif
+#ifndef DUPMASK
+#define DUPMASK 0x0u
+#endif
 
 __device__ __forceinline__ float bf_lo(unsigned u) { return __uint_as_float(u << 16); }
 __device__ __forceinline__ float bf_hi(unsigned u) { return __uint_as_float(u & 0xffff0000u); }
@@ -195,6 +199,13 @@
 #define LDS_WAIT() asm volatile("s_waitcnt lgkmcnt(0)" ::: "memory")
 #define WG_BAR() do { asm volatile("s_waitcnt lgkmcnt(0)" ::: "memory"); __builtin_amdgcn_s_barrier(); asm volatile("" ::: "memory"); } while (0)
 
+__device__ __forceinline__ float fma_(float a, float b, float c) { float d; asm("v_fma_f32 %0, %1, %2, %3" : "=v"(d) : "v"(a), "v"(b), "v"(c)); return d; }
+__device__ __forceinline__ float mul_(float a, float b) { float d; asm("v_mul_f32 %0, %1, %2" : "=v"(d) : "v"(a), "v"(b)); return d; }
+__device__ __forceinline__ float add_(float a, float b) { float d; asm("v_add_f32 %0, %1, %2" : "=v"(d) : "v"(a), "v"(b)); return d; }
+#define LO2(v) __builtin_shufflevector((v), (v), 0, 1)
+#define HI2(v) __builtin_shufflevector((v), (v), 2, 3)
+__device__ __forceinline__ f32x2 pfma(f32x2 a, f32x2 b, f32x2 c) { return __builtin_elementwise_fma(a, b, c); }
+__device__ __forceinline__ f32x2 bc2(float x) { return (f32x2){x, x}; }
 template <int CTRL> __device__ __forceinline__ float dppf(float x) {
     return __int_as_float(__builtin_amdgcn_update_dpp(0, __float_as_int(x), CTRL, 0xF, 0xF, true));
 }
@@ -417,9 +428,10 @@
 constexpr int GD_STEP = 276, GD_BUF = TS * GD_STEP;
 constexpr int GD_LDS_OFF = 2 * RW_BUF;
 
-__device__ __forceinline__ void rwkv_scan(LAS float* lds, const bf16* __restrict__ R, const bf16* __restrict__ Kp, const bf16* __restrict__ KK, const bf16* __restrict__ BP,
+template <int MODE> __device__ __forceinline__ void rwkv_scan(LAS float* lds, const bf16* __restrict__ R, const bf16* __restrict__ Kp, const bf16* __restrict__ KK, const bf16* __restrict__ BP,
                                           const float* __restrict__ DEC, const bf16* __restrict__ V, bf16* __restrict__ Y, int tid, int lane, int wave) {
-    const int pair = blockIdx.x >> 2, s = blockIdx.x & 3, b = pair >> 3, h = pair & 7;
+    const int xcd_ = blockIdx.x & 7, j_ = blockIdx.x >> 3;
+    const int pair = xcd_ * 8 + (j_ >> 2), s = j_ & 3, b = pair >> 3, h = pair & 7;
     const size_t mrow0 = (size_t)b * TSEQ; const int colh = h * 64; const int i = tid;
     const int a_arr = i >> 7, a_step = (i & 127) >> 3, a_seg = i & 7;
     const bf16* srcA0 = (a_arr == 0 ? R : Kp) + (mrow0 + a_step) * 512 + colh + a_seg * 8;
@@ -433,7 +445,7 @@
     const float sg1 = a_arr == 0 ? -1.0f : 1.0f;
     const int dD = d_step * RW_STEP + 64 + d_seg * 4, dV = v_step * RW_STEP + 320 + v_seg * 8;
     const int kq = lane & 15, rl = wave * 4 + (lane >> 4);
-    float S0 = 0.f, S1 = 0.f, S2 = 0.f, S3 = 0.f;
+    f32x2 Sa = {0.f, 0.f}, Sb = {0.f, 0.f};
     u32x4 gA0, gA1, gV; f32x4 gD;
     gV = (u32x4){0u, 0u, 0u, 0u};
     constexpr size_t CH = (size_t)TS * 512;
@@ -443,37 +455,49 @@
         unpack8(gA1, f); *(LAS f32x4*)((B) + dA1) = (f32x4){f[0] * sg1, f[1] * sg1, f[2] * sg1, f[3] * sg1}; *(LAS f32x4*)((B) + dA1 + 4) = (f32x4){f[4] * sg1, f[5] * sg1, f[6] * sg1, f[7] * sg1}; \
         *(LAS f32x4*)((B) + dD) = gD; \
         if (i < 32) { unpack8(gV, f); *(LAS f32x4*)((B) + dV) = (f32x4){f[0], f[1], f[2], f[3]}; *(LAS f32x4*)((B) + dV + 4) = (f32x4){f[4], f[5], f[6], f[7]}; } } while (0)
-    RW_LOAD(0); RW_WRITE(lds); WG_BAR();
+    if (!(MODE & 2)) { RW_LOAD(0); RW_WRITE(lds); } WG_BAR();
     constexpr int NCH = TSEQ / TS;
     for (int c = 0; c < NCH; ++c) {
-        if (c + 1 < NCH) RW_LOAD(c + 1);
+        if (!(MODE & 2) && c + 1 < NCH) RW_LOAD(c + 1);
         const LAS float* B = lds + (c & 1) * RW_BUF;
         float ykeep = 0.f;
+        struct RwOp { f32x4 r, w, k, a, b; float v; } ops[4];
+#define RW_LD(j) do { const LAS float* P_ = B + (j) * RW_STEP; RwOp& d_ = ops[(j) & 3]; d_.a = *(const LAS f32x4*)(P_ + 192 + kq * 4); d_.w = *(const LAS f32x4*)(P_ + 64 + kq * 4); \
+            d_.k = *(const LAS f32x4*)(P_ + 128 + kq * 4); d_.v = P_[320 + rl]; d_.b = *(const LAS f32x4*)(P_ + 256 + kq * 4); d_.r = *(const LAS f32x4*)(P_ + kq * 4); } while (0)
+        if (!(MODE & 1)) {
+        RW_LD(0); RW_LD(1);
 #pragma unroll
         for (int st = 0; st < TS; ++st) {
-            const LAS float* P = B + st * RW_STEP;
-            const f32x4 rr = *(const LAS f32x4*)(P + kq * 4), ww = *(const LAS f32x4*)(P + 64 + kq * 4), kk = *(const LAS f32x4*)(P + 128 + kq * 4),
-                        aa = *(const LAS f32x4*)(P + 192 + kq * 4), bb = *(const LAS f32x4*)(P + 256 + kq * 4);
-            const float vv = P[320 + rl];
-            float sa = S0 * aa[0] + S1 * aa[1] + S2 * aa[2] + S3 * aa[3];
-            const float t0 = S0 * ww[0] + vv * kk[0], t1 = S1 * ww[1] + vv * kk[1], t2 = S2 * ww[2] + vv * kk[2], t3 = S3 * ww[3] + vv * kk[3];
+            if (st + 2 < TS) RW_LD(st + 2);
+            const RwOp& o_ = ops[st & 3];
+            f32x2 p = Sa * LO2(o_.a); p = pfma(Sb, HI2(o_.a), p);
+            float sa = p[0] + p[1];
+            float yy = 0.f;
+            if (st > 0) { const RwOp& pr_ = ops[(st - 1) & 3]; f32x2 y2 = Sa * LO2(pr_.r); y2 = pfma(Sb, HI2(pr_.r), y2); yy = y2[0] + y2[1]; }
+            const f32x2 vv2 = bc2(o_.v);
+            const f32x2 ta = pfma(Sa, LO2(o_.w), vv2 * LO2(o_.k)), tb = pfma(Sb, HI2(o_.w), vv2 * HI2(o_.k));
             sa = red16(sa);
-            S0 = sa * bb[0] + t0; S1 = sa * bb[1] + t1; S2 = sa * bb[2] + t2; S3 = sa * bb[3] + t3;
-            float y = S0 * rr[0] + S1 * rr[1] + S2 * rr[2] + S3 * rr[3];
-            y = red16(y);
-            ykeep = (kq == st) ? y : ykeep;
-        }
+            if (st > 0) { yy = red16(yy); ykeep = (kq == st - 1) ? yy : ykeep; }
+            const f32x2 sa2 = bc2(sa);
+            Sa = pfma(sa2, LO2(o_.b), ta); Sb = pfma(sa2, HI2(o_.b), tb);
+            __builtin_amdgcn_sched_barrier(0);
+        }
+        { const RwOp& pr_ = ops[(TS - 1) & 3]; f32x2 y2 = Sa * LO2(pr_.r); y2 = pfma(Sb, HI2(pr_.r), y2);
+          const float y = red16(y2[0] + y2[1]); ykeep = (kq == TS - 1) ? y : ykeep; }
+        }
+#undef RW_LD
         { const unsigned short yb = (unsigned short)(pk2(ykeep, 0.f) & 0xffffu); Y[(mrow0 + (size_t)c * TS + kq) * 512 + colh + 16 * s + rl] = yb; }
-        if (c + 1 < NCH) { LAS float* Bn = lds + ((c + 1) & 1) * RW_BUF; RW_WRITE(Bn); }
+        if (!(MODE & 2) && c + 1 < NCH) { LAS float* Bn = lds + ((c + 1) & 1) * RW_BUF; RW_WRITE(Bn); }
         WG_BAR();
     }
 #undef RW_LOAD
 #undef RW_WRITE
 }
 
-__device__ __forceinline__ void gdn_scan(LAS float* lds, const bf16* __restrict__ GQ, const bf16* __restrict__ GK, const bf16* __restrict__ GV,
+template <int MODE> __device__ __forceinline__ void gdn_scan(LAS float* lds, const bf16* __restrict__ GQ, const bf16* __restrict__ GK, const bf16* __restrict__ GV,
                                          const float* __restrict__ ALPHA, const float* __restrict__ BETA, bf16* __restrict__ O, int tid, int lane, int wave) {
-    const int pair = blockIdx.x >> 3, s = blockIdx.x & 7, b = pair >> 2, h = pair & 3;
+    const int xcd_ = blockIdx.x & 7, j_ = blockIdx.x >> 3;
+    const int pair = xcd_ * 4 + (j_ >> 3), s = j_ & 7, b = pair >> 2, h = pair & 3;
     const size_t mrow0 = (size_t)b * TSEQ; const int colh = h * 128; const int i = tid - 256;
     const int q_step = i >> 4, q_seg = i & 15;
     const bf16* srcQ = GQ + (mrow0 + q_step) * 512 + colh + q_seg * 8;
@@ -485,9 +509,9 @@
     const float* srcAl = ALPHA + (mrow0 + s_step) * 4 + h; const float* srcBe = BETA + (mrow0 + s_step) * 4 + h;
     const int dQ = q_step * GD_STEP + q_seg * 8, dK = dQ + 128, dV = v_step * GD_STEP + 256 + v_seg * 8, dS = s_step * GD_STEP + 272;
     const int kq = lane & 15, rl = (wave - 4) * 4 + (lane >> 4);
-    float S[8];
-#pragma unroll
-    for (int e = 0; e < 8; ++e) S[e] = 0.f;
+    f32x2 S2[4];
+#pragma unroll
+    for (int e = 0; e < 4; ++e) S2[e] = (f32x2){0.f, 0.f};
     u32x4 gQ, gK, gV; float gBv = 0.f, gAl = 0.f, gBe = 0.f;
     gV = (u32x4){0u, 0u, 0u, 0u};
     constexpr size_t CH = (size_t)TS * 512; constexpr size_t CH4 = (size_t)TS * 4;
@@ -499,31 +523,39 @@
         if (i < 32) { unpack8(gV, f); *(LAS f32x4*)((B) + dV) = (f32x4){f[0] * gBv, f[1] * gBv, f[2] * gBv, f[3] * gBv}; *(LAS f32x4*)((B) + dV + 4) = (f32x4){f[4] * gBv, f[5] * gBv, f[6] * gBv, f[7] * gBv}; } \
         else if (i < 48) { *(LAS f32x2*)((B) + dS) = (f32x2){gAl * gBe, gAl}; } } while (0)
     LAS float* base = lds + GD_LDS_OFF;
-    GD_LOAD(0); GD_WRITE(base); WG_BAR();
+    if (!(MODE & 2)) { GD_LOAD(0); GD_WRITE(base); } WG_BAR();
     constexpr int NCH = TSEQ / TS;
     for (int c = 0; c < NCH; ++c) {
-        if (c + 1 < NCH) GD_LOAD(c + 1);
+        if (!(MODE & 2) && c + 1 < NCH) GD_LOAD(c + 1);
         const LAS float* B = base + (c & 1) * GD_BUF;
         float okeep = 0.f;
+        struct GdOp { f32x4 q0, q1, k0, k1; float bv; f32x2 sc; } ops[4];
+#define GD_LD(j) do { const LAS float* P_ = B + (j) * GD_STEP; GdOp& d_ = ops[(j) & 3]; d_.k0 = *(const LAS f32x4*)(P_ + 128 + kq * 4); d_.k1 = *(const LAS f32x4*)(P_ + 192 + kq * 4); \
+            d_.sc = *(const LAS f32x2*)(P_ + 272); d_.bv = P_[256 + rl]; d_.q0 = *(const LAS f32x4*)(P_ + kq * 4); d_.q1 = *(const LAS f32x4*)(P_ + 64 + kq * 4); } while (0)
+        if (!(MODE & 1)) {
+        GD_LD(0); GD_LD(1);
 #pragma unroll
         for (int st = 0; st < TS; ++st) {
-            const LAS float* P = B + st * GD_STEP;
-            const f32x4 q0 = *(const LAS f32x4*)(P + kq * 4), q1 = *(const LAS f32x4*)(P + 64 + kq * 4), k0 = *(const LAS f32x4*)(P + 128 + kq * 4), k1 = *(const LAS f32x4*)(P + 192 + kq * 4);
-            const float bv = P[256 + rl]; const f32x2 sc = *(const LAS f32x2*)(P + 272);
-            float sa = S[0] * k0[0] + S[1] * k0[1] + S[2] * k0[2] + S[3] * k0[3] + S[4] * k1[0] + S[5] * k1[1] + S[6] * k1[2] + S[7] * k1[3];
-            float T[8];
-#pragma unroll
-            for (int e = 0; e < 8; ++e) T[e] = S[e] * sc[1];
+            if (st + 2 < TS) GD_LD(st + 2);
+            const GdOp& o_ = ops[st & 3];
+            f32x2 p = S2[0] * LO2(o_.k0); p = pfma(S2[1], HI2(o_.k0), p); p = pfma(S2[2], LO2(o_.k1), p); p = pfma(S2[3], HI2(o_.k1), p);
+            float sa = p[0] + p[1];
+            float oo = 0.f;
+            if (st > 0) { const GdOp& pr_ = ops[(st - 1) & 3]; f32x2 q2 = S2[0] * LO2(pr_.q0); q2 = pfma(S2[1], HI2(pr_.q0), q2); q2 = pfma(S2[2], LO2(pr_.q1), q2); q2 = pfma(S2[3], HI2(pr_.q1), q2); oo = q2[0] + q2[1]; }
+            const f32x2 al2 = bc2(o_.sc[1]);
+            const f32x2 T0 = S2[0] * al2, T1 = S2[1] * al2, T2 = S2[2] * al2, T3 = S2[3] * al2;
             sa = red16(sa);
-            const float cc = bv - sc[0] * sa;
-            S[0] = T[0] + cc * k0[0]; S[1] = T[1] + cc * k0[1]; S[2] = T[2] + cc * k0[2]; S[3] = T[3] + cc * k0[3];
-            S[4] = T[4] + cc * k1[0]; S[5] = T[5] + cc * k1[1]; S[6] = T[6] + cc * k1[2]; S[7] = T[7] + cc * k1[3];
-            float o = S[0] * q0[0] + S[1] * q0[1] + S[2] * q0[2] + S[3] * q0[3] + S[4] * q1[0] + S[5] * q1[1] + S[6] * q1[2] + S[7] * q1[3];
-            o = red16(o);
-            okeep = (kq == st) ? o : okeep;
-        }
+            if (st > 0) { oo = red16(oo); okeep = (kq == st - 1) ? oo : okeep; }
+            const f32x2 cc2 = bc2(__builtin_fmaf(-o_.sc[0], sa, o_.bv));
+            S2[0] = pfma(cc2, LO2(o_.k0), T0); S2[1] = pfma(cc2, HI2(o_.k0), T1); S2[2] = pfma(cc2, LO2(o_.k1), T2); S2[3] = pfma(cc2, HI2(o_.k1), T3);
+            __builtin_amdgcn_sched_barrier(0);
+        }
+        { const GdOp& pr_ = ops[(TS - 1) & 3]; f32x2 q2 = S2[0] * LO2(pr_.q0); q2 = pfma(S2[1], HI2(pr_.q0), q2); q2 = pfma(S2[2], LO2(pr_.q1), q2); q2 = pfma(S2[3], HI2(pr_.q1), q2);
+          const float o = red16(q2[0] + q2[1]); okeep = (kq == TS - 1) ? o : okeep; }
+        }
+#undef GD_LD
         { const unsigned short ob = (unsigned short)(pk2(okeep, 0.f) & 0xffffu); O[(mrow0 + (size_t)c * TS + kq) * 512 + colh + 16 * s + rl] = ob; }
-        if (c + 1 < NCH) { LAS float* Bn = base + ((c + 1) & 1) * GD_BUF; GD_WRITE(Bn); }
+        if (!(MODE & 2) && c + 1 < NCH) { LAS float* Bn = base + ((c + 1) & 1) * GD_BUF; GD_WRITE(Bn); }
         WG_BAR();
     }
 #undef GD_LOAD
@@ -537,11 +569,12 @@
     extern __shared__ __attribute__((aligned(16))) unsigned char lds_raw[];
     cg::grid_group grid = cg::this_grid();
     LAS unsigned char* lds = (LAS unsigned char*)lds_raw;
-    const int tid = threadIdx.x, lane = tid & 63, wave = __builtin_amdgcn_readfirstlane(tid >> 6);
+    const int tid_top = threadIdx.x;
     const int G = gridDim.x, bx = blockIdx.x;
-    const int gw = bx * NWAVES + wave, NGW = G * NWAVES;
+    const int NGW = G * NWAVES;
     unsigned char* ws_top = args.ws; unsigned char* dob_top = (unsigned char*)args.out;
 #define DECL_PTRS() \
+    int tid = tid_top; asm volatile("" : "+v"(tid)); const int lane = tid & 63, wave = __builtin_amdgcn_readfirstlane(tid >> 6), gw = bx * NWAVES + wave; (void)lane; (void)gw; \
     GAS unsigned char* wsg = (GAS unsigned char*)ws_top; GAS unsigned char* dobg = (GAS unsigned char*)dob_top; asm volatile("" : "+s"(wsg), "+s"(dobg)); \
     unsigned char* ws = (unsigned char*)wsg; unsigned char* dob = (unsigned char*)dobg; \
     const float* x = args.in[I_X]; \
@@ -557,10 +590,10 @@
     bf16* Hh = (bf16*)(ws + WS_H); bf16* ACT = (bf16*)(ws + WS_ACT); \
     float* RS2 = (float*)(ws + CTL_RS2); float* RS3 = (float*)(ws + CTL_RS3); \
     float* X2 = (float*)dob;
-    if (tid < 64) ((LAS unsigned*)(lds + 131072))[tid] = 0u;
+    if (tid_top < 64) ((LAS unsigned*)(lds + 131072))[tid_top] = 0u;
     __syncthreads();
     XcdBarrier bar = xcd_barrier_post((unsigned*)(ws_top + 16384), (volatile LAS unsigned*)(lds + 131072 + 64));
-    if (tid == 0) { unsigned nloc, nx; xcd_barrier_complete(bar.bar, bar.x, nloc, nx); bar.st[0] = nloc; bar.st[1] = nx; }
+    if (tid_top == 0) { unsigned nloc, nx; xcd_barrier_complete(bar.bar, bar.x, nloc, nx); bar.st[0] = nloc; bar.st[1] = nx; }
     __syncthreads();
 #ifdef USE_CG
 #define GRID_BAR() do { __syncthreads(); grid.sync(); } while (0)
@@ -568,6 +601,7 @@
 #define GRID_BAR() xcd_barrier(bar)
 #endif
 
+    _Pragma("unroll 1") for (int rep_ = 0; rep_ < 1 + (int)((DUPMASK >> 0) & 1u); ++rep_) {
     if (PHMASK & (1u << 0)) {
         DECL_PTRS();
         LAS float* scr = (LAS float*)(lds + wave * 8448);
@@ -621,6 +655,8 @@
         }
     }
     GRID_BAR();
+    }
+    _Pragma("unroll 1") for (int rep_ = 0; rep_ < 1 + (int)((DUPMASK >> 1) & 1u); ++rep_) {
     if (PHMASK & (1u << 1)) {
         DECL_PTRS();
         int kq_ = DM; asm volatile("" : "+s"(kq_));
@@ -629,6 +665,8 @@
         pg8::gemm_phase<EpiP1, pg8::StaticOrder, true, true>(lds, g, S, E);
     }
     GRID_BAR();
+    }
+    _Pragma("unroll 1") for (int rep_ = 0; rep_ < 1 + (int)((DUPMASK >> 2) & 1u); ++rep_) {
     if (PHMASK & (1u << 2)) {
         DECL_PTRS();
         const float* mu = args.in[I_MU]; const float* k_k = args.in[I_KK]; const float* cw = args.in[I_GCONV];
@@ -698,6 +736,8 @@
         }
     }
     GRID_BAR();
+    }
+    _Pragma("unroll 1") for (int rep_ = 0; rep_ < 1 + (int)((DUPMASK >> 3) & 1u); ++rep_) {
     if (PHMASK & (1u << 3)) {
         DECL_PTRS();
         int kl = 256; asm volatile("" : "+s"(kl));
@@ -706,12 +746,22 @@
         pg8::gemm_phase<EpiP3, pg8::StaticOrder, true, true>(lds, g, S, E);
     }
     GRID_BAR();
+    }
+    _Pragma("unroll 1") for (int rep_ = 0; rep_ < 1 + (int)((DUPMASK >> 4) & 1u); ++rep_) {
     if (PHMASK & (1u << 4)) {
         DECL_PTRS();
-        if (wave < 4) rwkv_scan((LAS float*)lds, Rb, Kb, KKb, BPb, DEC, Vb, Yb, tid, lane, wave);
-        else gdn_scan((LAS float*)lds, GQ, GK, GV, ALPHA, BETA, Ob, tid, lane, wave);
+        if (wave < 4) rwkv_scan<0>((LAS float*)lds, Rb, Kb, KKb, BPb, DEC, Vb, Yb, tid, lane, wave);
+        else gdn_scan<0>((LAS float*)lds, GQ, GK, GV, ALPHA, BETA, Ob, tid, lane, wave);
+#ifdef SHADOW_A
+        GRID_BAR();
+        { bf16* DUMMY = (bf16*)(ws + 242 * MiB);
+        if (wave < 4) rwkv_scan<SHADOW_A>((LAS float*)lds, Rb, Kb, KKb, BPb, DEC, Vb, DUMMY, tid, lane, wave);
+        else gdn_scan<SHADOW_B>((LAS float*)lds, GQ, GK, GV, ALPHA, BETA, DUMMY, tid, lane, wave); }
+#endif
     }
     GRID_BAR();
+    }
+    _Pragma("unroll 1") for (int rep_ = 0; rep_ < 1 + (int)((DUPMASK >> 5) & 1u); ++rep_) {
     if (PHMASK & (1u << 5)) {
         DECL_PTRS();
         LAS float* scr = (LAS float*)(lds + wave * 8448);
@@ -751,6 +801,8 @@
         }
     }
     GRID_BAR();
+    }
+    _Pragma("unroll 1") for (int rep_ = 0; rep_ < 1 + (int)((DUPMASK >> 6) & 1u); ++rep_) {
     if (PHMASK & (1u << 6)) {
         DECL_PTRS();
         int kq_ = 512; asm volatile("" : "+s"(kq_));
@@ -759,6 +811,8 @@
         pg8::gemm_phase<EpiP6, PairOrder, true, true>(lds, g, S, E);
     }
     GRID_BAR();
+    }
+    _Pragma("unroll 1") for (int rep_ = 0; rep_ < 1 + (int)((DUPMASK >> 7) & 1u); ++rep_) {
     if (PHMASK & (1u << 7)) {
         DECL_PTRS();
         int kq_ = 1024; asm volatile("" : "+s"(kq_));
@@ -767,9 +821,11 @@
         pg8::gemm_phase<EpiRes, pg8::StaticOrder, true, true>(lds, g, S, E);
     }
     GRID_BAR();
+    }
 #pragma unroll 1
     for (int hh = 0; hh < 2; ++hh) {
         const int roff = hh * 16384;
+        _Pragma("unroll 1") for (int rep_ = 0; rep_ < 1 + (int)((DUPMASK >> 8) & 1u); ++rep_) {
         if (PHMASK & (1u << 8)) {
         DECL_PTRS();
             int kq_ = 1024; asm volatile("" : "+s"(kq_));
@@ -778,6 +834,8 @@
             pg8::gemm_phase<EpiP8, pg8::StaticOrder, true, true>(lds, g, S, E);
         }
         GRID_BAR();
+        }
+        _Pragma("unroll 1") for (int rep_ = 0; rep_ < 1 + (int)((DUPMASK >> 9) & 1u); ++rep_) {
             if (PHMASK & (1u << 9)) {
         DECL_PTRS();
             const float* fcw = args.in[I_FCONV];
@@ -809,6 +867,7 @@
             }
         }
         GRID_BAR();
+        }
             if (PHMASK & (1u << 10)) {
         DECL_PTRS();
             int kq_ = FFH; asm volatile("" : "+s"(kq_));
```

Measured after the change: 2.439 ms. -7.0%, faster.
